# Performance work log

Hardware: AMD Instinct MI355X
Metric: run time of the kernel (lower is better)

Reference implementation:

```python
"""Conditioned hybrid decoder trunk: 4 layers of a causal hybrid stack.

Even layers: one combined input projection feeds two parallel head groups,
  A = LongNet-style dilated sliding-window attention, mixture of (window, dilation)
      pairs (128,1), (512,4), (2048,16), merged by softmax denominators, and
  B = Griffin RG-LRU recurrent branch (width-4 causal depthwise conv, block-diagonal
      gates, gated linear recurrence) multiplied by a GeLU gate branch.
  Outputs are concatenated and mapped by one output projection.
Odd layers: one combined input projection feeds
  C = sliding-window (128) grouped-query attention with learned per-head sinks,
      computed in banded 128-query blocks, and
  D = S5-style complex-diagonal MIMO state-space layer (ZOH, associative scan) + GLU.
  Outputs are concatenated and mapped by one output projection.
Every layer: RMSNorm pre-norm + adaLN shift/scale/gate from conditioning c for both the
mixer and the gated ConvFFN channel mixer (causal depthwise conv width 3). Final RMSNorm.

Inputs:  x (BATCH, SEQ, D_MODEL) f32, c (BATCH, D_MODEL) f32, positions (BATCH, SEQ) int32,
         plus all parameters (see setup_inputs).
Output:  (BATCH, SEQ, D_MODEL).
"""
import math
import jax, jax.numpy as jnp
from jax import lax

D_MODEL = 2048
BATCH = 4
SEQ = 2048
DEPTH = 4

N_EVEN = (DEPTH + 1) // 2
N_ODD = DEPTH // 2
BLOCK = 128
ROPE_THETA = 10000.0
NORM_EPS = 1e-6

A_HEAD_DIM = 128
A_HEADS = D_MODEL // 2 // A_HEAD_DIM
A_WIDTH = A_HEADS * A_HEAD_DIM
A_PATTERNS = ((128, 1), (512, 4), (2048, 16))
B_WIDTH = D_MODEL // 2
B_BLOCKS = 8
B_BLOCK_DIM = B_WIDTH // B_BLOCKS
B_CONV = 4
LRU_C = 8.0
EVEN_IN = 3 * A_WIDTH + 2 * B_WIDTH
EVEN_MIX = A_WIDTH + B_WIDTH

C_HEAD_DIM = 64
C_HEADS = D_MODEL // 2 // C_HEAD_DIM
C_KV_HEADS = C_HEADS // 8
C_GROUP = C_HEADS // C_KV_HEADS
C_WIDTH = C_HEADS * C_HEAD_DIM
C_KV_WIDTH = C_KV_HEADS * C_HEAD_DIM
C_WINDOW = 128
D_WIDTH = D_MODEL // 2
D_GROUP_DIM = 16
D_GROUPS = D_WIDTH // D_GROUP_DIM
D_STATE = 64
ODD_IN = C_WIDTH + 2 * C_KV_WIDTH + D_WIDTH
ODD_MIX = C_WIDTH + D_WIDTH

D_FF = ((8 * D_MODEL // 3 + 127) // 128) * 128
FFN_CONV = 3


F32 = jnp.float32


def rmsnorm(x, g):
    x32 = x.astype(F32)
    y = x32 * lax.rsqrt(jnp.mean(x32 * x32, axis=-1, keepdims=True) + NORM_EPS)
    return (y * g.astype(F32)).astype(x.dtype)


def modulate(h, shift, scale):
    return (h.astype(F32) * (1.0 + scale[:, None]) + shift[:, None]).astype(h.dtype)


def rope(x, positions):
    half = x.shape[-1] // 2
    inv = ROPE_THETA ** (-jnp.arange(half, dtype=F32) / half)
    ang = positions.astype(F32)[..., None] * inv
    cos, sin = jnp.cos(ang)[:, :, None, :], jnp.sin(ang)[:, :, None, :]
    x1, x2 = x[..., :half].astype(F32), x[..., half:].astype(F32)
    return jnp.concatenate([x1 * cos - x2 * sin, x2 * cos + x1 * sin], axis=-1)


def causal_dwconv(x, w, b):
    k, s = w.shape[0], x.shape[1]
    xp = jnp.pad(x, ((0, 0), (k - 1, 0), (0, 0)))
    out = b
    for i in range(k):
        out = out + w[i] * xp[:, i:i + s]
    return out


def linear_scan(a, b):
    def combine(l, r):
        al, bl = l
        ar, br = r
        return ar * al, ar * bl + br
    _, h = lax.associative_scan(combine, (a, b), axis=1)
    return h


def banded_window_attention(q, k, v, max_dist):
    '''Causal window softmax attention in banded query blocks.
    q: (N, R, L, Dh) (R query heads share one k/v head), k, v: (N, L, Dh).
    Query t attends keys t-max_dist .. t. Returns normalised output (N, R, L, Dh)
    and log-sum-exp of the scores (N, R, L).'''
    n, r, l, dh = q.shape
    blk = min(BLOCK, l)
    nb = l // blk
    pad = -(-max_dist // blk) * blk
    span = pad + blk
    kp = jnp.pad(k.astype(F32), ((0, 0), (pad, 0), (0, 0)))
    vp = jnp.pad(v.astype(F32), ((0, 0), (pad, 0), (0, 0)))
    idx = jnp.arange(nb)[:, None] * blk + jnp.arange(span)[None, :]
    kb, vb = kp[:, idx], vp[:, idx]
    qb = q.astype(F32).reshape(n, r, nb, blk, dh)
    s = jnp.einsum('nrbqd,nbkd->nrbqk', qb, kb) * (dh ** -0.5)
    qi = jnp.arange(blk)[:, None]
    kj = jnp.arange(span)[None, :]
    dist = qi + pad - kj
    kpos = jnp.arange(nb)[:, None, None] * blk + kj[None] - pad
    valid = (dist >= 0) & (dist <= max_dist) & (kpos >= 0)
    s = jnp.where(valid, s, -jnp.inf)
    m = jnp.max(s, axis=-1, keepdims=True)
    p = jnp.exp(s - m)
    den = jnp.sum(p, axis=-1)
    o = jnp.einsum('nrbqk,nbkd->nrbqd', p, vb) / den[..., None]
    lse = m[..., 0] + jnp.log(den)
    return o.reshape(n, r, l, dh), lse.reshape(n, r, l)


def dilated_window_attention(q, k, v):
    b, s, h, dh = q.shape
    outs, lses = [], []
    for window, dil in A_PATTERNS:
        l = s // dil
        def to_sub(t):
            return t.reshape(b, l, dil, h, dh).transpose(0, 2, 3, 1, 4).reshape(b * dil * h, l, dh)
        o, lse = banded_window_attention(to_sub(q)[:, None], to_sub(k), to_sub(v), window // dil)
        outs.append(o.reshape(b, dil, h, l, dh).transpose(0, 3, 1, 2, 4).reshape(b, s, h, dh))
        lses.append(lse.reshape(b, dil, h, l).transpose(0, 3, 1, 2).reshape(b, s, h))
    w = jax.nn.softmax(jnp.stack(lses, axis=0), axis=0)
    return jnp.einsum('pbsh,pbshd->bshd', w, jnp.stack(outs, axis=0))


def rg_lru(xb, conv_w, conv_b, ga_w, ga_b, gx_w, gx_b, lam):
    b, s, _ = xb.shape
    xc = causal_dwconv(xb.astype(F32), conv_w.astype(F32), conv_b.astype(F32))
    xh = xc.reshape(b, s, B_BLOCKS, B_BLOCK_DIM)
    r = jax.nn.sigmoid(jnp.einsum('bshi,hij->bshj', xh, ga_w.astype(F32)).reshape(b, s, B_WIDTH) + ga_b.astype(F32))
    i = jax.nn.sigmoid(jnp.einsum('bshi,hij->bshj', xh, gx_w.astype(F32)).reshape(b, s, B_WIDTH) + gx_b.astype(F32))
    log_a = -LRU_C * r * jax.nn.softplus(-lam.astype(F32))
    a = jnp.exp(log_a)
    mult = jnp.sqrt(-jnp.expm1(2.0 * log_a))
    return linear_scan(a, mult * (i * xc))


def sink_window_attention(q, k, v, sinks):
    b, s, _, dh = q.shape
    qg = q.reshape(b, s, C_KV_HEADS, C_GROUP, dh).transpose(0, 2, 3, 1, 4).reshape(b * C_KV_HEADS, C_GROUP, s, dh)
    kg = k.transpose(0, 2, 1, 3).reshape(b * C_KV_HEADS, s, dh)
    vg = v.transpose(0, 2, 1, 3).reshape(b * C_KV_HEADS, s, dh)
    o, lse = banded_window_attention(qg, kg, vg, C_WINDOW - 1)
    sink = sinks.astype(F32).reshape(1, C_KV_HEADS, C_GROUP, 1)
    keep = jax.nn.sigmoid(lse.reshape(b, C_KV_HEADS, C_GROUP, s) - sink)
    o = o.reshape(b, C_KV_HEADS, C_GROUP, s, dh) * keep[..., None]
    return o.transpose(0, 3, 1, 2, 4).reshape(b, s, C_WIDTH)


def s5_ssm(u, a_re, a_im, b_re, b_im, c_re, c_im, d_skip, log_dt, glu_w, glu_b):
    b, s, _ = u.shape
    u32 = u.astype(F32).reshape(b, s, D_GROUPS, D_GROUP_DIM)
    lam = lax.complex(a_re.astype(F32), a_im.astype(F32))
    dt = jnp.exp(log_dt.astype(F32))[:, None]
    a_bar = jnp.exp(lam * dt)
    b_mat = lax.complex(b_re.astype(F32), b_im.astype(F32))
    b_bar = ((a_bar - 1.0) / lam)[..., None] * b_mat
    bu = jnp.einsum('bsgc,gpc->bsgp', u32.astype(jnp.complex64), b_bar)
    state = linear_scan(jnp.broadcast_to(a_bar, bu.shape), bu)
    c_mat = lax.complex(c_re.astype(F32), c_im.astype(F32))
    y = jnp.einsum('bsgp,gcp->bsgc', state, c_mat).real + d_skip.astype(F32).reshape(D_GROUPS, D_GROUP_DIM) * u32
    z = jax.nn.gelu(y.reshape(b, s, D_WIDTH))
    return z * jax.nn.sigmoid(z @ glu_w.astype(F32) + glu_b.astype(F32))


def even_mixer(h, positions, w_in, conv_w, conv_b, ga_w, ga_b, gx_w, gx_b, lam, w_out):
    b, s, _ = h.shape
    proj = h @ w_in
    q, k, v, xb, yb = jnp.split(proj, [A_WIDTH, 2 * A_WIDTH, 3 * A_WIDTH, 3 * A_WIDTH + B_WIDTH], axis=-1)
    q = rope(q.reshape(b, s, A_HEADS, A_HEAD_DIM), positions)
    k = rope(k.reshape(b, s, A_HEADS, A_HEAD_DIM), positions)
    attn = dilated_window_attention(q, k, v.reshape(b, s, A_HEADS, A_HEAD_DIM)).reshape(b, s, A_WIDTH)
    lru = rg_lru(xb, conv_w, conv_b, ga_w, ga_b, gx_w, gx_b, lam) * jax.nn.gelu(yb.astype(F32))
    return jnp.concatenate([attn, lru], axis=-1).astype(h.dtype) @ w_out


def odd_mixer(h, positions, w_in, sinks, a_re, a_im, b_re, b_im, c_re, c_im, d_skip, log_dt, glu_w, glu_b, w_out):
    b, s, _ = h.shape
    proj = h @ w_in
    q, k, v, u = jnp.split(proj, [C_WIDTH, C_WIDTH + C_KV_WIDTH, C_WIDTH + 2 * C_KV_WIDTH], axis=-1)
    q = rope(q.reshape(b, s, C_HEADS, C_HEAD_DIM), positions)
    k = rope(k.reshape(b, s, C_KV_HEADS, C_HEAD_DIM), positions)
    attn = sink_window_attention(q, k, v.reshape(b, s, C_KV_HEADS, C_HEAD_DIM), sinks)
    ssm = s5_ssm(u, a_re, a_im, b_re, b_im, c_re, c_im, d_skip, log_dt, glu_w, glu_b)
    return jnp.concatenate([attn, ssm], axis=-1).astype(h.dtype) @ w_out


def conv_ffn(h, w_in, conv_w, conv_b, w_out):
    u = causal_dwconv((h @ w_in).astype(F32), conv_w.astype(F32), conv_b.astype(F32))
    g, v = jnp.split(u, 2, axis=-1)
    return (jax.nn.gelu(g) * v).astype(h.dtype) @ w_out


def setup_inputs(seed: int = 0) -> dict:
    key = jax.random.key(seed)
    ks = iter(jax.random.split(key, 48))

    def nrm(shape, scale):
        return scale * jax.random.normal(next(ks), shape, F32)

    def unif(shape, lo, hi):
        return jax.random.uniform(next(ks), shape, F32, lo, hi)

    x = nrm((BATCH, SEQ, D_MODEL), 1.0)
    c = nrm((BATCH, D_MODEL), 1.0)
    positions = (jax.random.randint(next(ks), (BATCH, 1), 0, 1024, dtype=jnp.int32)
                 + jnp.arange(SEQ, dtype=jnp.int32)[None, :])
    gate_offset = jnp.repeat(jnp.array([0.0, 0.0, 1.0, 0.0, 0.0, 1.0], F32), D_MODEL)
    ada_w = nrm((DEPTH, D_MODEL, 6 * D_MODEL), 0.1 * D_MODEL ** -0.5)
    ada_b = nrm((DEPTH, 6 * D_MODEL), 0.02) + gate_offset
    norm_mix = 1.0 + nrm((DEPTH, D_MODEL), 0.05)
    norm_ffn = 1.0 + nrm((DEPTH, D_MODEL), 0.05)
    norm_final = 1.0 + nrm((D_MODEL,), 0.05)

    ev_w_in = nrm((N_EVEN, D_MODEL, EVEN_IN), D_MODEL ** -0.5)
    ev_conv_w = nrm((N_EVEN, B_CONV, B_WIDTH), B_CONV ** -0.5)
    ev_conv_b = nrm((N_EVEN, B_WIDTH), 0.02)
    ev_gate_a_w = nrm((N_EVEN, B_BLOCKS, B_BLOCK_DIM, B_BLOCK_DIM), B_BLOCK_DIM ** -0.5)
    ev_gate_a_b = nrm((N_EVEN, B_WIDTH), 0.02)
    ev_gate_x_w = nrm((N_EVEN, B_BLOCKS, B_BLOCK_DIM, B_BLOCK_DIM), B_BLOCK_DIM ** -0.5)
    ev_gate_x_b = nrm((N_EVEN, B_WIDTH), 0.02)
    a_pow_c = unif((N_EVEN, B_WIDTH), 0.9, 0.999)
    a_base = a_pow_c ** (1.0 / LRU_C)
    ev_lambda = jnp.log(a_base) - jnp.log1p(-a_base)
    ev_w_out = nrm((N_EVEN, EVEN_MIX, D_MODEL), EVEN_MIX ** -0.5)

    od_w_in = nrm((N_ODD, D_MODEL, ODD_IN), D_MODEL ** -0.5)
    od_sinks = 3.0 + nrm((N_ODD, C_HEADS), 1.0)
    od_a_re = -0.5 + nrm((N_ODD, D_GROUPS, D_STATE), 0.01)
    od_a_im = math.pi * jnp.arange(D_STATE, dtype=F32) + nrm((N_ODD, D_GROUPS, D_STATE), 0.01)
    od_b_re = nrm((N_ODD, D_GROUPS, D_STATE, D_GROUP_DIM), (2.0 * D_GROUP_DIM) ** -0.5)
    od_b_im = nrm((N_ODD, D_GROUPS, D_STATE, D_GROUP_DIM), (2.0 * D_GROUP_DIM) ** -0.5)
    od_c_re = nrm((N_ODD, D_GROUPS, D_GROUP_DIM, D_STATE), (2.0 * D_STATE) ** -0.5)
    od_c_im = nrm((N_ODD, D_GROUPS, D_GROUP_DIM, D_STATE), (2.0 * D_STATE) ** -0.5)
    od_d = nrm((N_ODD, D_WIDTH), 0.5)
    od_log_dt = unif((N_ODD, D_GROUPS), math.log(1e-3), math.log(1e-1))
    od_glu_w = nrm((N_ODD, D_WIDTH, D_WIDTH), D_WIDTH ** -0.5)
    od_glu_b = nrm((N_ODD, D_WIDTH), 0.02)
    od_w_out = nrm((N_ODD, ODD_MIX, D_MODEL), ODD_MIX ** -0.5)

    ffn_w_in = nrm((DEPTH, D_MODEL, 2 * D_FF), D_MODEL ** -0.5)
    ffn_conv_w = nrm((DEPTH, FFN_CONV, 2 * D_FF), FFN_CONV ** -0.5)
    ffn_conv_b = nrm((DEPTH, 2 * D_FF), 0.02)
    ffn_w_out = nrm((DEPTH, D_FF, D_MODEL), D_FF ** -0.5)

    return {'x': x, 'c': c, 'positions': positions,
            'ada_w': ada_w, 'ada_b': ada_b, 'norm_mix': norm_mix, 'norm_ffn': norm_ffn, 'norm_final': norm_final,
            'ev_w_in': ev_w_in, 'ev_conv_w': ev_conv_w, 'ev_conv_b': ev_conv_b,
            'ev_gate_a_w': ev_gate_a_w, 'ev_gate_a_b': ev_gate_a_b, 'ev_gate_x_w': ev_gate_x_w, 'ev_gate_x_b': ev_gate_x_b,
            'ev_lambda': ev_lambda, 'ev_w_out': ev_w_out,
            'od_w_in': od_w_in, 'od_sinks': od_sinks, 'od_a_re': od_a_re, 'od_a_im': od_a_im,
            'od_b_re': od_b_re, 'od_b_im': od_b_im, 'od_c_re': od_c_re, 'od_c_im': od_c_im,
            'od_d': od_d, 'od_log_dt': od_log_dt, 'od_glu_w': od_glu_w, 'od_glu_b': od_glu_b, 'od_w_out': od_w_out,
            'ffn_w_in': ffn_w_in, 'ffn_conv_w': ffn_conv_w, 'ffn_conv_b': ffn_conv_b, 'ffn_w_out': ffn_w_out}


def reference(x, c, positions, ada_w, ada_b, norm_mix, norm_ffn, norm_final,
              ev_w_in, ev_conv_w, ev_conv_b, ev_gate_a_w, ev_gate_a_b, ev_gate_x_w, ev_gate_x_b, ev_lambda, ev_w_out,
              od_w_in, od_sinks, od_a_re, od_a_im, od_b_re, od_b_im, od_c_re, od_c_im, od_d, od_log_dt,
              od_glu_w, od_glu_b, od_w_out,
              ffn_w_in, ffn_conv_w, ffn_conv_b, ffn_w_out):
    cond = jax.nn.silu(c.astype(F32))
    for layer in range(DEPTH):
        mod = cond @ ada_w[layer].astype(F32) + ada_b[layer].astype(F32)
        sh1, sc1, g1, sh2, sc2, g2 = jnp.split(mod, 6, axis=-1)
        h = modulate(rmsnorm(x, norm_mix[layer]), sh1, sc1)
        if layer % 2 == 0:
            e = layer // 2
            y = even_mixer(h, positions, ev_w_in[e], ev_conv_w[e], ev_conv_b[e], ev_gate_a_w[e], ev_gate_a_b[e],
                           ev_gate_x_w[e], ev_gate_x_b[e], ev_lambda[e], ev_w_out[e])
        else:
            o = layer // 2
            y = odd_mixer(h, positions, od_w_in[o], od_sinks[o], od_a_re[o], od_a_im[o], od_b_re[o], od_b_im[o],
                          od_c_re[o], od_c_im[o], od_d[o], od_log_dt[o], od_glu_w[o], od_glu_b[o], od_w_out[o])
        x = x + (g1[:, None] * y.astype(F32)).astype(x.dtype)
        h = modulate(rmsnorm(x, norm_ffn[layer]), sh2, sc2)
        f = conv_ffn(h, ffn_w_in[layer], ffn_conv_w[layer], ffn_conv_b[layer], ffn_w_out[layer])
        x = x + (g2[:, None] * f.astype(F32)).astype(x.dtype)
    return rmsnorm(x, norm_final)
```

## Files before the change

kernel.hip:

```cpp
#include <hip/hip_runtime.h>
#include <cstdio>
#include <cstdint>
namespace pg8 {
#define PG8_LAS __attribute__((address_space(3)))
typedef unsigned short bf16_t;
typedef short bf16x8 __attribute__((ext_vector_type(8)));
typedef float f32x4 __attribute__((ext_vector_type(4)));
typedef unsigned u32x4 __attribute__((ext_vector_type(4)));
typedef unsigned u32x2 __attribute__((ext_vector_type(2)));
constexpr int BM = 256, BK = 64, HALF = 128, HTB = HALF * BK * 2  , STAGE_BYTES = 8 * HTB, NXCD = 8, WGM = 8;

__host__ __device__ __forceinline__ int lds_byte(int r, int c) { const int st = (r >> 4) * 2 + (c >> 5), rr = r & 15, cc = c & 31, ob = rr * 64 + cc * 2; return st * 1024 + (ob ^ (((ob >> 9) & 1) << 5)); }
__host__ __device__ __forceinline__ void stage_rc(int b, int& R, int& C) { const int st = b / 1024, sb = b % 1024, swz = sb ^ (((sb >> 9) & 1) << 5); R = (st >> 1) * 16 + swz / 64; C = (st & 1) * 32 + (swz % 64) / 2; }
__host__ __device__ __forceinline__ int perm32(int rho) { const int n = rho >> 4, i = rho & 15; return 8 * (i >> 2) + 4 * n + (i & 3); }

struct Unit { int pm, pn; };
struct Gemm { const bf16_t* A; const bf16_t* Bt; int M, N, K; };

struct StaticOrder {
    int nM, nN, nwg, G, c;
    __host__ __device__ void init(int M, int N, int G_, int c_) { nM = M / BM; nN = N / BM; nwg = nM * nN; G = G_; c = c_; }
    __host__ __device__ bool next(int i, Unit& u) const {
        const long L = (long)i * G + c; if (L >= nwg) return false;
        int wgid = (int)L; { const int q = nwg / NXCD, r = nwg % NXCD, xcd = wgid % NXCD, off = wgid / NXCD; wgid = (xcd < r ? xcd * (q + 1) : r * (q + 1) + (xcd - r) * q) + off; }
        const int nig = WGM * nN, gid = wgid / nig, fm = gid * WGM, gsz = (nM - fm) < WGM ? (nM - fm) : WGM;
        u.pm = fm + ((wgid % nig) % gsz); u.pn = (wgid % nig) / gsz; return true;
    }
    __device__ __forceinline__ void a_ready(const Unit&) const {}
    __device__ __forceinline__ void done(const Unit&) const {}
};

__device__ __forceinline__ unsigned cvt_pk_bf16(float lo, float hi) { unsigned r; asm volatile("v_cvt_pk_bf16_f32 %0, %1, %2" : "=v"(r) : "v"(lo), "v"(hi)); return r; }
__device__ __forceinline__ u32x4 pack8(const f32x4 a, const f32x4 b) { u32x4 w; w.x = cvt_pk_bf16(a[0], a[1]); w.y = cvt_pk_bf16(a[2], a[3]); w.z = cvt_pk_bf16(b[0], b[1]); w.w = cvt_pk_bf16(b[2], b[3]); return w; }
__device__ __forceinline__ float bf_lo(unsigned w) { return __uint_as_float(w << 16); }
__device__ __forceinline__ float bf_hi(unsigned w) { return __uint_as_float(w & 0xffff0000u); }
__device__ __forceinline__ float gelu_tanh(float x) {
    const float u = x * (0.7978845608f + 0.0356774081f * x * x);
    const float e = __builtin_amdgcn_exp2f(-2.885390082f * u);
    return x * __builtin_amdgcn_rcpf(1.0f + e);
}
__device__ __forceinline__ f32x4 gelu4(const f32x4 v) { return (f32x4){gelu_tanh(v[0]), gelu_tanh(v[1]), gelu_tanh(v[2]), gelu_tanh(v[3])}; }
__device__ __forceinline__ float sigmoidf_fast(float x) { return __builtin_amdgcn_rcpf(1.0f + __builtin_amdgcn_exp2f(-1.4426950409f * x)); }

__device__ __forceinline__ void build_rtab(const float* ssp, int row_base, PG8_LAS float* rtab, int wr, int wc, int fr, int fq) {
    const int t = (wr * 4 + wc) * 64 + fq * 16 + fr, row = t >> 1, hf = t & 1; const float* p = ssp + (size_t)(row_base + row) * 32 + 16 * hf;
    const f32x4 p0 = *(const f32x4*)p, p1 = *(const f32x4*)(p + 4), p2 = *(const f32x4*)(p + 8), p3 = *(const f32x4*)(p + 12);
    float s = (((p0[0] + p0[1]) + (p0[2] + p0[3])) + ((p1[0] + p1[1]) + (p1[2] + p1[3]))) + (((p2[0] + p2[1]) + (p2[2] + p2[3])) + ((p3[0] + p3[1]) + (p3[2] + p3[3])));
    s += __shfl_xor(s, 1);
    if (hf == 0) rtab[row] = rsqrtf(s * (1.0f / 2048.0f) + 1e-6f);
    asm volatile("s_waitcnt lgkmcnt(0)" ::: "memory"); __builtin_amdgcn_s_barrier(); asm volatile("" ::: "memory");
}

struct EpiStore {
    static constexpr bool PERM = true, AFTER_DRAIN = false;
    bf16_t* O; int ldc;
    __device__ __forceinline__ void operator()(const f32x4 (&acc)[2][2][4][2], const Unit& u, int wr, int wc, int fr, int fq) const {
        const int row0 = u.pm * BM + wr * 64 + fr, col0 = u.pn * BM + wc * 32 + 8 * fq;
#pragma unroll
        for (int ai = 0; ai < 2; ++ai)
#pragma unroll
            for (int m = 0; m < 4; ++m) { bf16_t* rowp = O + (size_t)(row0 + ai * HALF + m * 16) * ldc + col0;
#pragma unroll
                for (int bj = 0; bj < 2; ++bj) *(u32x4*)(rowp + bj * HALF) = pack8(acc[ai][bj][m][0], acc[ai][bj][m][1]); }
    }
};

struct EpiEvenIn {
    static constexpr bool PERM = true, AFTER_DRAIN = false;
    bf16_t *Q; const float *cosT, *sinT; float qscale; const float *ss, *cv; PG8_LAS float* rtab;
    __device__ __forceinline__ void operator()(const f32x4 (&acc)[2][2][4][2], const Unit& u, int wr, int wc, int fr, int fq) const {
        const int row0 = u.pm * BM + wr * 64 + fr;
        build_rtab(ss, u.pm * BM, rtab, wr, wc, fr, fq);
        f32x4 cv4[2][2];
#pragma unroll
        for (int bj = 0; bj < 2; ++bj)
#pragma unroll
            for (int n = 0; n < 2; ++n) cv4[bj][n] = *(const f32x4*)(cv + (size_t)(u.pm >> 3) * 5120 + u.pn * BM + bj * HALF + wc * 32 + 8 * fq + 4 * n);
        if (u.pn < 8) {
            bf16_t* dst = Q + (size_t)(u.pn >> 2) * (8u << 20); const float sc = (u.pn < 4) ? qscale : 1.0f;
            const int head = (u.pn & 3) * 2 + (wc >> 1), i0 = (wc & 1) * 32 + 8 * fq;
#pragma unroll
            for (int ai = 0; ai < 2; ++ai)
#pragma unroll
                for (int m = 0; m < 4; ++m) { const int row = row0 + ai * HALF + m * 16; const float rrm = rtab[wr * 64 + ai * HALF + m * 16 + fr];
                    const f32x4 c0 = *(const f32x4*)(cosT + (size_t)row * 64 + i0), c1 = *(const f32x4*)(cosT + (size_t)row * 64 + i0 + 4);
                    const f32x4 s0 = *(const f32x4*)(sinT + (size_t)row * 64 + i0), s1 = *(const f32x4*)(sinT + (size_t)row * 64 + i0 + 4);
                    const f32x4 a0 = acc[ai][0][m][0] * rrm + cv4[0][0], a1 = acc[ai][0][m][1] * rrm + cv4[0][1], b0 = acc[ai][1][m][0] * rrm + cv4[1][0], b1 = acc[ai][1][m][1] * rrm + cv4[1][1];
                    const f32x4 o10 = (a0 * c0 - b0 * s0) * sc, o11 = (a1 * c1 - b1 * s1) * sc, o20 = (b0 * c0 + a0 * s0) * sc, o21 = (b1 * c1 + a1 * s1) * sc;
                    bf16_t* rp = dst + (size_t)row * 1024 + head * 128 + i0;
                    *(u32x4*)(rp) = pack8(o10, o11); *(u32x4*)(rp + 64) = pack8(o20, o21); }
        } else {
            const int sel = (u.pn - 8) >> 2; bf16_t* dst = Q + (size_t)(u.pn >> 2) * (8u << 20); const int col0 = (u.pn & 3) * 256 + wc * 32 + 8 * fq;
#pragma unroll
            for (int ai = 0; ai < 2; ++ai)
#pragma unroll
                for (int m = 0; m < 4; ++m) { bf16_t* rowp = dst + (size_t)(row0 + ai * HALF + m * 16) * 1024 + col0; const float rrm = rtab[wr * 64 + ai * HALF + m * 16 + fr];
#pragma unroll
                    for (int bj = 0; bj < 2; ++bj) { f32x4 v0 = acc[ai][bj][m][0] * rrm + cv4[bj][0], v1 = acc[ai][bj][m][1] * rrm + cv4[bj][1];
                        if (sel == 2) { v0 = gelu4(v0); v1 = gelu4(v1); }
                        *(u32x4*)(rowp + bj * HALF) = pack8(v0, v1); } }
        }
    }
};

struct EpiOddIn {
    static constexpr bool PERM = true, AFTER_DRAIN = false;
    bf16_t *Q, *K, *V, *U; const float *cosT, *sinT; float qscale; const float *ss, *cv; PG8_LAS float* rtab;
    __device__ __forceinline__ void operator()(const f32x4 (&acc)[2][2][4][2], const Unit& u, int wr, int wc, int fr, int fq) const {
        const int row0 = u.pm * BM + wr * 64 + fr;
        build_rtab(ss, u.pm * BM, rtab, wr, wc, fr, fq);
        f32x4 cv4[2][2];
#pragma unroll
        for (int bj = 0; bj < 2; ++bj)
#pragma unroll
            for (int n = 0; n < 2; ++n) cv4[bj][n] = *(const f32x4*)(cv + (size_t)(u.pm >> 3) * 2304 + u.pn * BM + bj * HALF + wc * 32 + 8 * fq + 4 * n);
        if (u.pn < 4 || (u.pn == 4 && wc < 2)) {
            const bool isq = u.pn < 4; const float sc = isq ? qscale : 1.0f;
            bf16_t* dst = isq ? Q + (u.pn * 4 + wc) * 64 : K + wc * 64; const int pitch = isq ? 1024 : 128;
#pragma unroll
            for (int ai = 0; ai < 2; ++ai)
#pragma unroll
                for (int m = 0; m < 4; ++m) { const int row = row0 + ai * HALF + m * 16; const float rrm = rtab[wr * 64 + ai * HALF + m * 16 + fr];
                    const f32x4 c0 = *(const f32x4*)(cosT + (size_t)row * 32 + 8 * fq), c1 = *(const f32x4*)(cosT + (size_t)row * 32 + 8 * fq + 4);
                    const f32x4 s0 = *(const f32x4*)(sinT + (size_t)row * 32 + 8 * fq), s1 = *(const f32x4*)(sinT + (size_t)row * 32 + 8 * fq + 4);
                    const f32x4 a0 = acc[ai][0][m][0] * rrm + cv4[0][0], a1 = acc[ai][0][m][1] * rrm + cv4[0][1], b0 = acc[ai][1][m][0] * rrm + cv4[1][0], b1 = acc[ai][1][m][1] * rrm + cv4[1][1];
                    const f32x4 o10 = (a0 * c0 - b0 * s0) * sc, o11 = (a1 * c1 - b1 * s1) * sc, o20 = (b0 * c0 + a0 * s0) * sc, o21 = (b1 * c1 + a1 * s1) * sc;
                    bf16_t* rp = dst + (size_t)row * pitch + 8 * fq;
                    *(u32x4*)(rp) = pack8(o10, o11); *(u32x4*)(rp + 32) = pack8(o20, o21); }
        } else if (u.pn == 4) {
#pragma unroll
            for (int ai = 0; ai < 2; ++ai)
#pragma unroll
                for (int m = 0; m < 4; ++m) { bf16_t* rowp = V + (size_t)(row0 + ai * HALF + m * 16) * 128 + (wc - 2) * 32 + 8 * fq; const float rrm = rtab[wr * 64 + ai * HALF + m * 16 + fr];
#pragma unroll
                    for (int bj = 0; bj < 2; ++bj) *(u32x4*)(rowp + bj * 64) = pack8(acc[ai][bj][m][0] * rrm + cv4[bj][0], acc[ai][bj][m][1] * rrm + cv4[bj][1]); }
        } else {
            const int col0 = (u.pn - 5) * 256 + wc * 32 + 8 * fq;
#pragma unroll
            for (int ai = 0; ai < 2; ++ai)
#pragma unroll
                for (int m = 0; m < 4; ++m) { bf16_t* rowp = U + (size_t)(row0 + ai * HALF + m * 16) * 1024 + col0; const float rrm = rtab[wr * 64 + ai * HALF + m * 16 + fr];
#pragma unroll
                    for (int bj = 0; bj < 2; ++bj) *(u32x4*)(rowp + bj * HALF) = pack8(acc[ai][bj][m][0] * rrm + cv4[bj][0], acc[ai][bj][m][1] * rrm + cv4[bj][1]); }
        }
    }
};

struct EpiResid {
    static constexpr bool PERM = true, AFTER_DRAIN = false;
    const float* base; float* out; const float* gate; bf16_t* Hn; const float* gn; const float* scn; float* ssn;
    __device__ __forceinline__ void operator()(const f32x4 (&acc)[2][2][4][2], const Unit& u, int wr, int wc, int fr, int fq) const {
        const int row0 = u.pm * BM + wr * 64 + fr, col0 = u.pn * BM + wc * 32 + 8 * fq; const float* gp = gate + (size_t)(u.pm >> 3) * 12288 + col0;
        f32x4 gv[2][2], an[2][2];
#pragma unroll
        for (int bj = 0; bj < 2; ++bj)
#pragma unroll
            for (int n = 0; n < 2; ++n) { gv[bj][n] = *(const f32x4*)(gp + bj * HALF + n * 4);
                an[bj][n] = Hn ? *(const f32x4*)(gn + col0 + bj * HALF + n * 4) * (1.0f + *(const f32x4*)(scn + (size_t)(u.pm >> 3) * 12288 + col0 + bj * HALF + n * 4)) : (f32x4){0.f, 0.f, 0.f, 0.f}; }
#pragma unroll
        for (int ai = 0; ai < 2; ++ai)
#pragma unroll
            for (int m = 0; m < 4; ++m) { const int row = row0 + ai * HALF + m * 16; const size_t off = (size_t)row * 2048 + col0; float s2 = 0.f;
#pragma unroll
                for (int bj = 0; bj < 2; ++bj) { const f32x4 b0 = *(const f32x4*)(base + off + bj * HALF), b1 = *(const f32x4*)(base + off + bj * HALF + 4);
                    const f32x4 o0 = b0 + gv[bj][0] * acc[ai][bj][m][0], o1 = b1 + gv[bj][1] * acc[ai][bj][m][1];
                    *(f32x4*)(out + off + bj * HALF) = o0; *(f32x4*)(out + off + bj * HALF + 4) = o1;
                    if (Hn) { s2 += ((o0[0] * o0[0] + o0[1] * o0[1]) + (o0[2] * o0[2] + o0[3] * o0[3])) + ((o1[0] * o1[0] + o1[1] * o1[1]) + (o1[2] * o1[2] + o1[3] * o1[3]));
                        *(u32x4*)(Hn + off + bj * HALF) = pack8(o0 * an[bj][0], o1 * an[bj][1]); } }
                if (Hn) { s2 += __shfl_xor(s2, 16); s2 += __shfl_xor(s2, 32); if (fq == 0) ssn[(size_t)row * 32 + u.pn * 4 + wc] = s2; }
            }
    }
};

struct EpiGlu {
    static constexpr bool PERM = true, AFTER_DRAIN = false;
    const bf16_t* Z; bf16_t* MIX; const float* gb;
    __device__ __forceinline__ void operator()(const f32x4 (&acc)[2][2][4][2], const Unit& u, int wr, int wc, int fr, int fq) const {
        const int row0 = u.pm * BM + wr * 64 + fr, col0 = u.pn * BM + wc * 32 + 8 * fq;
        f32x4 bv[2][2];
#pragma unroll
        for (int bj = 0; bj < 2; ++bj)
#pragma unroll
            for (int n = 0; n < 2; ++n) bv[bj][n] = *(const f32x4*)(gb + col0 + bj * HALF + 4 * n);
#pragma unroll
        for (int ai = 0; ai < 2; ++ai)
#pragma unroll
            for (int m = 0; m < 4; ++m) { const size_t row = (size_t)(row0 + ai * HALF + m * 16);
#pragma unroll
                for (int bj = 0; bj < 2; ++bj) { const u32x4 zr = *(const u32x4*)(Z + row * 1024 + col0 + bj * HALF);
                    const f32x4 v0 = acc[ai][bj][m][0] + bv[bj][0], v1 = acc[ai][bj][m][1] + bv[bj][1];
                    const f32x4 z0 = (f32x4){bf_lo(zr.x), bf_hi(zr.x), bf_lo(zr.y), bf_hi(zr.y)}, z1 = (f32x4){bf_lo(zr.z), bf_hi(zr.z), bf_lo(zr.w), bf_hi(zr.w)};
                    const f32x4 o0 = (f32x4){z0[0] * sigmoidf_fast(v0[0]), z0[1] * sigmoidf_fast(v0[1]), z0[2] * sigmoidf_fast(v0[2]), z0[3] * sigmoidf_fast(v0[3])};
                    const f32x4 o1 = (f32x4){z1[0] * sigmoidf_fast(v1[0]), z1[1] * sigmoidf_fast(v1[1]), z1[2] * sigmoidf_fast(v1[2]), z1[3] * sigmoidf_fast(v1[3])};
                    *(u32x4*)(MIX + row * 2048 + 1024 + col0 + bj * HALF) = pack8(o0, o1); } }
    }
};

__device__ __forceinline__ float dpp_ror1(float v) { return __builtin_bit_cast(float, __builtin_amdgcn_update_dpp(0, __builtin_bit_cast(int, v), 0x121, 0xf, 0xf, false)); }
__device__ __forceinline__ float dpp_ror2(float v) { return __builtin_bit_cast(float, __builtin_amdgcn_update_dpp(0, __builtin_bit_cast(int, v), 0x122, 0xf, 0xf, false)); }
__device__ __forceinline__ float dpp_shr1(float old, float v) { return __builtin_bit_cast(float, __builtin_amdgcn_update_dpp(__builtin_bit_cast(int, old), __builtin_bit_cast(int, v), 0x111, 0xf, 0xf, false)); }
__device__ __forceinline__ float dpp_shr2(float old, float v) { return __builtin_bit_cast(float, __builtin_amdgcn_update_dpp(__builtin_bit_cast(int, old), __builtin_bit_cast(int, v), 0x112, 0xf, 0xf, false)); }
struct EpiFfnIn {
    static constexpr bool PERM = true, AFTER_DRAIN = false;
    bf16_t* ACT; float* halo_first; float* halo_last; const float* cw; const float* cb; PG8_LAS float* exch; const float *ss, *cv;
    __device__ __forceinline__ void operator()(f32x4 (&acc)[2][2][4][2], const Unit& u, int wr, int wc, int fr, int fq) const {
        asm volatile("" : "+v"(fr), "+v"(fq));
        const int jj0 = wc * 32 + 8 * fq, jcol = u.pn * 128 + jj0;
        build_rtab(ss, u.pm * BM, exch + 1536, wr, wc, fr, fq);
        {
            f32x4 cv4[2][2];
#pragma unroll
            for (int bj = 0; bj < 2; ++bj)
#pragma unroll
                for (int n = 0; n < 2; ++n) cv4[bj][n] = *(const f32x4*)(cv + (size_t)(u.pm >> 3) * 11008 + u.pn * BM + bj * HALF + jj0 + 4 * n);
#pragma unroll
            for (int ai = 0; ai < 2; ++ai)
#pragma unroll
                for (int m = 0; m < 4; ++m) { const float r = exch[1536 + ai * HALF + wr * 64 + m * 16 + fr];
#pragma unroll
                    for (int bj = 0; bj < 2; ++bj)
#pragma unroll
                        for (int n = 0; n < 2; ++n) acc[ai][bj][m][n] = acc[ai][bj][m][n] * r + cv4[bj][n]; }
        }
        if (fr >= 14) { const int r2 = fr - 14;
#pragma unroll
            for (int bj = 0; bj < 2; ++bj)
#pragma unroll
                for (int n = 0; n < 2; ++n) {
                    *(PG8_LAS f32x4*)(exch + ((wr * 2 + r2) * 2 + bj) * 128 + jj0 + 4 * n) = acc[0][bj][3][n];
                    if (wr == 0) *(PG8_LAS f32x4*)(exch + ((2 * 2 + r2) * 2 + bj) * 128 + jj0 + 4 * n) = acc[1][bj][3][n];
                    else *(f32x4*)(halo_last + ((size_t)(u.pm * 2 + r2) * 2 + bj) * 5504 + jcol + 4 * n) = acc[1][bj][3][n];
                } }
        if (wr == 0 && fr < 2) {
#pragma unroll
            for (int bj = 0; bj < 2; ++bj)
#pragma unroll
                for (int n = 0; n < 2; ++n) *(f32x4*)(halo_first + ((size_t)(u.pm * 2 + fr) * 2 + bj) * 5504 + jcol + 4 * n) = acc[0][bj][0][n]; }
        asm volatile("s_waitcnt lgkmcnt(0)" ::: "memory"); __builtin_amdgcn_s_barrier(); asm volatile("" ::: "memory");
        const bool seq_start = (u.pm & 7) == 0;
#pragma unroll
        for (int n = 0; n < 2; ++n) {
            f32x4 w0[2], w1[2], w2[2], bb[2];
#pragma unroll
            for (int bj = 0; bj < 2; ++bj) { const int col = bj * 5504 + jcol + 4 * n;
                w0[bj] = *(const f32x4*)(cw + col); w1[bj] = *(const f32x4*)(cw + 11008 + col); w2[bj] = *(const f32x4*)(cw + 22016 + col); bb[bj] = *(const f32x4*)(cb + col); }
#pragma unroll
            for (int ai = 0; ai < 2; ++ai) {
                f32x4 prev[2];
                const int slot = 2 * ai + wr - 1;
#pragma unroll
                for (int bj = 0; bj < 2; ++bj) prev[bj] = (slot >= 0) ? *(const PG8_LAS f32x4*)(exch + ((slot * 2 + (fr & 1)) * 2 + bj) * 128 + jj0 + 4 * n) : (f32x4){0.f, 0.f, 0.f, 0.f};
#pragma unroll
                for (int m = 0; m < 4; ++m) {
                    f32x4 cv[2];
#pragma unroll
                    for (int bj = 0; bj < 2; ++bj) { const f32x4 cur = acc[ai][bj][m][n]; f32x4 o;
#pragma unroll
                        for (int q = 0; q < 4; ++q) { const float um1 = dpp_shr1(dpp_ror1(prev[bj][q]), cur[q]), um2 = dpp_shr2(dpp_ror2(prev[bj][q]), cur[q]);
                            o[q] = bb[bj][q] + w0[bj][q] * um2 + w1[bj][q] * um1 + w2[bj][q] * cur[q]; }
                        cv[bj] = o; prev[bj] = cur; }
                    const f32x4 o0 = gelu4(cv[0]) * cv[1];
                    const bool skip = (ai == 0 && m == 0) && wr == 0 && fr < 2 && !seq_start;
                    if (!skip) { u32x2 w; w.x = cvt_pk_bf16(o0[0], o0[1]); w.y = cvt_pk_bf16(o0[2], o0[3]); *(u32x2*)(ACT + (size_t)(u.pm * BM + ai * HALF + wr * 64 + m * 16 + fr) * 5504 + jcol + 4 * n) = w; }
                }
            }
        }
    }
};
template <class Epi, class Sched, bool ALIGN_EPI = false, bool SP2 = false>
__device__ __forceinline__ void gemm_phase(PG8_LAS unsigned char* lds, const Gemm g, const Sched& S, const Epi& E, int tid_in) {
    int tid = tid_in; asm volatile("" : "+v"(tid));
    const int wid = __builtin_amdgcn_readfirstlane(tid >> 6), lane = tid & 63, wr = wid >> 2, wc = wid & 3, fr = lane & 15, fq = lane >> 4;
    const int K = g.K, nt = K / BK;
    unsigned voffA[2], voffB[2];
#pragma unroll
    for (int i = 0; i < 2; ++i) { int R, C; stage_rc(tid * 16 + i * 8192, R, C); const int Rb = Epi::PERM ? ((R & ~31) + perm32(R & 31)) : R;
        voffA[i] = (unsigned)(R * K + C) * 2u; voffB[i] = (unsigned)(Rb * K + C) * 2u; }
    const size_t kstep = (size_t)(BK * 2);
    const size_t hstep = (size_t)HALF * K * 2;
    const size_t tstep = 2 * hstep;
    const unsigned ldsw = (unsigned)wid * 1024u;
    const int aoff = lds_byte(wr * 64 + fr, fq * 8), boff = lds_byte(wc * 32 + fr, fq * 8);
#define PG8_SA(b, h) (((b) * 2 + (h)) * HTB)
#define PG8_SB(b, h) ((4 + (b) * 2 + (h)) * HTB)
#define PG8_STAGE(bufoff, gbase, voff) do { _Pragma("unroll") for (int _i = 0; _i < 2; ++_i) \
        __builtin_amdgcn_global_load_lds((const unsigned*)((const char*)(gbase) + (voff)[_i]), (PG8_LAS unsigned*)(lds + (bufoff) + ldsw + _i * 8192), 16, 0, 0); } while (0)
#define PG8_LDA(dst, b, h) do { _Pragma("unroll") for (int m = 0; m < 4; ++m) _Pragma("unroll") for (int k = 0; k < 2; ++k) dst[m][k] = *(const PG8_LAS bf16x8*)(lds + PG8_SA(b, h) + aoff + m * 2048 + k * 1024); } while (0)
#define PG8_LDB(dst, b, h) do { _Pragma("unroll") for (int n = 0; n < 2; ++n) _Pragma("unroll") for (int k = 0; k < 2; ++k) dst[n][k] = *(const PG8_LAS bf16x8*)(lds + PG8_SB(b, h) + boff + n * 2048 + k * 1024); } while (0)
#define PG8_MMA(ai, bj, At, Bt) do { __builtin_amdgcn_s_setprio(1); _Pragma("unroll") for (int m = 0; m < 4; ++m) _Pragma("unroll") for (int n = 0; n < 2; ++n) _Pragma("unroll") for (int k = 0; k < 2; ++k) \
        acc[ai][bj][m][n] = __builtin_amdgcn_mfma_f32_16x16x32_bf16(Bt[n][k], At[m][k], acc[ai][bj][m][n], 0, 0, 0); __builtin_amdgcn_s_setprio(0); } while (0)
#define PG8_WAIT_V(n) asm volatile("s_waitcnt vmcnt(" #n ")" ::: "memory")
#define PG8_WAIT_L(n) asm volatile("s_waitcnt lgkmcnt(" #n ")" ::: "memory")
#define PG8_BAR __builtin_amdgcn_s_barrier()
#define PG8_SCHED __builtin_amdgcn_sched_barrier(0)
    Unit cur, nxt; int ui = 0;
    if (!S.next(0, cur)) return;
    f32x4 acc[2][2][4][2];
#pragma unroll
    for (int a = 0; a < 2; ++a)
#pragma unroll
        for (int b = 0; b < 2; ++b)
#pragma unroll
            for (int m = 0; m < 4; ++m)
#pragma unroll
                for (int n = 0; n < 2; ++n) acc[a][b][m][n] = (f32x4){0.f, 0.f, 0.f, 0.f};
    bf16x8 At[4][2], B0[2][2], B1[2][2];
    const char* cA = (const char*)g.A + (size_t)cur.pm * tstep; const char* cB = (const char*)g.Bt + (size_t)cur.pn * tstep;
    S.a_ready(cur);
    if constexpr (SP2) {
        PG8_STAGE(PG8_SB(0, 0), cB, voffB); PG8_STAGE(PG8_SB(0, 1), cB + hstep, voffB); PG8_STAGE(PG8_SA(0, 0), cA, voffA); PG8_STAGE(PG8_SA(0, 1), cA + hstep, voffA);
        if (wr == 1) PG8_BAR;
        PG8_WAIT_V(2); PG8_BAR;
        PG8_STAGE(PG8_SB(1, 0), cB + kstep, voffB); PG8_STAGE(PG8_SA(1, 0), cA + kstep, voffA); PG8_STAGE(PG8_SB(1, 1), cB + hstep + kstep, voffB);
        PG8_WAIT_V(6); PG8_BAR;
    } else {
        PG8_STAGE(PG8_SB(0, 0), cB, voffB); PG8_STAGE(PG8_SA(0, 0), cA, voffA); PG8_STAGE(PG8_SB(0, 1), cB + hstep, voffB); PG8_STAGE(PG8_SA(0, 1), cA + hstep, voffA);
        if (wr == 1) PG8_BAR;
        PG8_WAIT_V(4); PG8_BAR;
        PG8_STAGE(PG8_SB(1, 0), cB + kstep, voffB); PG8_STAGE(PG8_SA(1, 0), cA + kstep, voffA); PG8_STAGE(PG8_SB(1, 1), cB + hstep + kstep, voffB);
        PG8_WAIT_V(6); PG8_BAR;
    }
    for (;;) {
        const bool has_next = S.next(ui + 1, nxt);
        const char* nA = has_next ? (const char*)g.A + (size_t)nxt.pm * tstep : cA; const char* nB = has_next ? (const char*)g.Bt + (size_t)nxt.pn * tstep : cB;
        for (int t = 0; t < nt; t += 2) {
            const bool last = (t == nt - 2);
            const char* a1 = cA + (size_t)(t + 1) * kstep;
            const char* a2 = last ? nA : cA + (size_t)(t + 2) * kstep; const char* b2 = last ? nB : cB + (size_t)(t + 2) * kstep;
            const char* a3 = a2 + kstep; const char* b3 = b2 + kstep;
            if (last && has_next) S.a_ready(nxt);
            if constexpr (SP2) {
            PG8_LDB(B0, 0, 0); PG8_LDB(B1, 0, 1); PG8_SCHED; PG8_LDA(At, 0, 0); PG8_STAGE(PG8_SA(1, 1), a1 + hstep, voffA);
            PG8_WAIT_V(8); PG8_WAIT_L(0); PG8_BAR; PG8_MMA(0, 0, At, B0); PG8_MMA(0, 1, At, B1); PG8_BAR; PG8_SCHED;
            PG8_LDA(At, 0, 1); PG8_STAGE(PG8_SB(0, 0), b2, voffB); PG8_STAGE(PG8_SB(0, 1), b2 + hstep, voffB); PG8_STAGE(PG8_SA(0, 0), a2, voffA);
            PG8_WAIT_V(8); PG8_WAIT_L(0); PG8_BAR; PG8_MMA(1, 0, At, B0); PG8_MMA(1, 1, At, B1); PG8_BAR; PG8_SCHED;
            PG8_LDB(B0, 1, 0); PG8_LDB(B1, 1, 1); PG8_SCHED; PG8_LDA(At, 1, 0); PG8_STAGE(PG8_SA(0, 1), a2 + hstep, voffA);
            PG8_WAIT_V(8); PG8_WAIT_L(0); PG8_BAR; PG8_MMA(0, 0, At, B0); PG8_MMA(0, 1, At, B1); PG8_BAR; PG8_SCHED;
            PG8_LDA(At, 1, 1); PG8_STAGE(PG8_SB(1, 0), b3, voffB); PG8_STAGE(PG8_SB(1, 1), b3 + hstep, voffB); PG8_STAGE(PG8_SA(1, 0), a3, voffA);
            PG8_WAIT_V(8); PG8_WAIT_L(0); PG8_BAR; PG8_MMA(1, 0, At, B0); PG8_MMA(1, 1, At, B1); PG8_BAR; PG8_SCHED;
            } else {
            PG8_LDB(B0, 0, 0); PG8_SCHED; PG8_LDA(At, 0, 0); PG8_STAGE(PG8_SA(1, 1), a1 + hstep, voffA);
            PG8_WAIT_L(8); PG8_BAR; PG8_WAIT_L(0); PG8_MMA(0, 0, At, B0); PG8_BAR; PG8_SCHED;
            PG8_LDB(B1, 0, 1); PG8_STAGE(PG8_SB(0, 0), b2, voffB);
            PG8_BAR; PG8_WAIT_L(0); PG8_MMA(0, 1, At, B1); PG8_BAR;
            PG8_LDA(At, 0, 1); PG8_STAGE(PG8_SA(0, 0), a2, voffA);
            PG8_BAR; PG8_WAIT_L(0); PG8_MMA(1, 0, At, B0); PG8_BAR; PG8_SCHED;
            PG8_STAGE(PG8_SB(0, 1), b2 + hstep, voffB);
            PG8_WAIT_V(6); PG8_BAR; PG8_MMA(1, 1, At, B1); PG8_BAR;
            PG8_LDB(B0, 1, 0); PG8_SCHED; PG8_LDA(At, 1, 0); PG8_STAGE(PG8_SA(0, 1), a2 + hstep, voffA);
            PG8_WAIT_L(8); PG8_BAR; PG8_WAIT_L(0); PG8_MMA(0, 0, At, B0); PG8_BAR; PG8_SCHED;
            PG8_LDB(B1, 1, 1); PG8_STAGE(PG8_SB(1, 0), b3, voffB);
            PG8_BAR; PG8_WAIT_L(0); PG8_MMA(0, 1, At, B1); PG8_BAR;
            PG8_LDA(At, 1, 1); PG8_STAGE(PG8_SA(1, 0), a3, voffA);
            PG8_BAR; PG8_WAIT_L(0); PG8_MMA(1, 0, At, B0); PG8_BAR; PG8_SCHED;
            PG8_STAGE(PG8_SB(1, 1), b3 + hstep, voffB);
            PG8_WAIT_V(6); PG8_BAR; PG8_MMA(1, 1, At, B1); PG8_BAR;
            }
        }
        if constexpr (ALIGN_EPI) { if (wr == 0) PG8_BAR; }
        if constexpr (!Epi::AFTER_DRAIN) { E(acc, cur, wr, wc, fr, fq); S.done(cur); }
        if (!has_next) break;
#pragma unroll
        for (int a = 0; a < 2; ++a)
#pragma unroll
            for (int b = 0; b < 2; ++b)
#pragma unroll
                for (int m = 0; m < 4; ++m)
#pragma unroll
                    for (int n = 0; n < 2; ++n) acc[a][b][m][n] = (f32x4){0.f, 0.f, 0.f, 0.f};
        cur = nxt; cA = nA; cB = nB; ++ui;
        if constexpr (ALIGN_EPI) { if (wr == 1) PG8_BAR; }
    }
    PG8_WAIT_V(0);
    if constexpr (!ALIGN_EPI) { if (wr == 0) PG8_BAR; }
    PG8_BAR;
    if constexpr (Epi::AFTER_DRAIN) { E.fused(acc, cur, wr, wc, fr, fq, lds, wid, lane); S.done(cur); }
#undef PG8_SA
#undef PG8_SB
#undef PG8_STAGE
#undef PG8_LDA
#undef PG8_LDB
#undef PG8_MMA
#undef PG8_WAIT_V
#undef PG8_WAIT_L
#undef PG8_BAR
#undef PG8_SCHED
}
}

constexpr int DM = 2048, NB = 4, SEQ = 2048, MT = NB * SEQ, NLAYER = 4;
constexpr int EVEN_IN = 5120, ODD_IN = 2304, DFF = 5504, DFF2 = 11008;
constexpr float LOG2E = 1.4426950408889634f;
constexpr float QSCALE_A = 0.08838834764831845f * LOG2E;
constexpr float QSCALE_C = 0.125f * LOG2E;
enum { I_X = 0, I_C, I_POS, I_ADA_W, I_ADA_B, I_NORM_MIX, I_NORM_FFN, I_NORM_FINAL,
       I_EV_W_IN, I_EV_CONV_W, I_EV_CONV_B, I_EV_GA_W, I_EV_GA_B, I_EV_GX_W, I_EV_GX_B, I_EV_LAMBDA, I_EV_W_OUT,
       I_OD_W_IN, I_OD_SINKS, I_OD_A_RE, I_OD_A_IM, I_OD_B_RE, I_OD_B_IM, I_OD_C_RE, I_OD_C_IM, I_OD_D, I_OD_LOG_DT, I_OD_GLU_W, I_OD_GLU_B, I_OD_W_OUT,
       I_FFN_W_IN, I_FFN_CONV_W, I_FFN_CONV_B, I_FFN_W_OUT, N_INPUTS };
constexpr size_t MiB = 1u << 20;
constexpr size_t WS_CTL = 0, CTL_ZERO_BYTES = 2 * MiB;
constexpr size_t WS_SS = 516 * MiB;
constexpr size_t WS_CVEC = 524288;
constexpr int CV_EVIN = 0, CV_ODIN = 2 * 4 * 5120, CV_FFIN = CV_ODIN + 2 * 4 * 2304;
constexpr int CV_TOTAL = CV_FFIN + 4 * 4 * 11008;
constexpr size_t WS_CVPART = 526 * MiB;
constexpr size_t WS_MOD = 11 * MiB;
constexpr size_t WS_COSA = 2 * MiB, WS_SINA = 4 * MiB, WS_COSC = 6 * MiB, WS_SINC = 7 * MiB;
constexpr size_t WS_S5T = 8 * MiB;
constexpr size_t WS_WGATE = 10 * MiB;
constexpr size_t WS_W_EVIN = 12 * MiB, WS_W_EVOUT = 52 * MiB, WS_W_ODIN = 68 * MiB, WS_W_ODOUT = 86 * MiB, WS_W_GLU = 102 * MiB, WS_W_FFIN = 106 * MiB, WS_W_FFOUT = 278 * MiB;
constexpr size_t WS_H = 364 * MiB, WS_MIX = 396 * MiB, WS_Q = 428 * MiB, WS_K = 444 * MiB, WS_V = 460 * MiB, WS_XB = 476 * MiB, WS_YB = 492 * MiB;
constexpr size_t WS_XC = 508 * MiB, WS_LA = 540 * MiB, WS_LB = 572 * MiB, WS_UFF = 604 * MiB, WS_ACT = 776 * MiB, WS_END = 862 * MiB;
constexpr size_t WS_HALO_F = 508 * MiB, WS_HALO_L = 512 * MiB;
constexpr int CW_BAR = 4096;
constexpr int RING_BYTES = 131072, LDSCTL_OFF = 143360, LDS_BYTES = 147456;

#define GAS __attribute__((address_space(1)))
#define LAS __attribute__((address_space(3)))
typedef unsigned short bf16;
typedef float f32x4 __attribute__((ext_vector_type(4)));
typedef float f32x2 __attribute__((ext_vector_type(2)));
typedef unsigned u32x4 __attribute__((ext_vector_type(4)));
typedef unsigned u32x2 __attribute__((ext_vector_type(2)));
#define LDS_WAIT() asm volatile("s_waitcnt lgkmcnt(0)" ::: "memory")
using pg8::cvt_pk_bf16; using pg8::bf_lo; using pg8::bf_hi; using pg8::gelu_tanh;
__device__ __forceinline__ float wave_sum(float v) {
#pragma unroll
    for (int o = 1; o < 64; o <<= 1) v += __shfl_xor(v, o);
    return v;
}
__device__ __forceinline__ unsigned short f2bf(float f) { return (unsigned short)(cvt_pk_bf16(f, 0.f) & 0xffffu); }
__device__ __forceinline__ float bf2f(unsigned short b) { return __uint_as_float(((unsigned)b) << 16); }

struct Params { const float* in[N_INPUTS]; float* out; unsigned char* ws; int lo, hi, li, pad; };
typedef const __attribute__((address_space(4))) Params* KP;
#define KPREF(P, kp0) KP kp_ = (kp0); asm volatile("" : "+s"(kp_)); const __attribute__((address_space(4))) Params& P = *kp_
#define PHASE_IDS() int tid = kwave_ * 64 + (int)__builtin_amdgcn_mbcnt_hi(~0u, __builtin_amdgcn_mbcnt_lo(~0u, 0u)); asm volatile("" : "+v"(tid)); const int lane = tid & 63, wave = __builtin_amdgcn_readfirstlane(tid >> 6); int bx = blockIdx.x; asm volatile("" : "+s"(bx)); const int G = gridDim.x; (void)lane; (void)wave; (void)G
#define XB_TMO      128
#define XB_XCNT(j)  (256  + 64 * (j))
#define XB_XSUB(j)  (1280 + 64 * (j))
#define XB_XGEN(j)  (2304 + 64 * (j))
#define XB_TOP      3328
#define XB_TOPGEN   3392
#define XCD_BAR_WORDS 3456
#define XB_SPIN_CAP (1u << 18)
#define LAS __attribute__((address_space(3)))

__device__ __forceinline__ unsigned xb_ld(unsigned* p)              { return __hip_atomic_load(p, __ATOMIC_RELAXED, __HIP_MEMORY_SCOPE_AGENT); }
__device__ __forceinline__ unsigned xb_add(unsigned* p, unsigned v) { return __hip_atomic_fetch_add(p, v, __ATOMIC_RELAXED, __HIP_MEMORY_SCOPE_AGENT); }
__device__ __forceinline__ unsigned xb_xcc_id() { return (unsigned)__builtin_amdgcn_s_getreg((3 << 11) | 20) & 0xFu; }
#define XB_SPIN(cond, bar) do { unsigned _sp = 0; while (cond) { __builtin_amdgcn_s_sleep(1); \
    if ((++_sp & 255u) == 0u) { if (xb_ld(&(bar)[XB_TMO])) break; if (_sp > XB_SPIN_CAP) { atomicAdd(&(bar)[XB_TMO], 1u); break; } } } } while (0)

struct XcdBarrier {
    unsigned* bar; unsigned x; unsigned w0;
    volatile LAS unsigned* st;
};

__device__ __forceinline__ XcdBarrier xcd_barrier_post(unsigned* bar, volatile LAS unsigned* st) {
    XcdBarrier b; b.bar = bar; b.x = xb_xcc_id(); b.st = st;
    if (threadIdx.x == 0) (void)xb_add(&bar[XB_XCNT(b.x)], 1u);
    b.w0 = 0u;
    return b;
}
__device__ __forceinline__ void xcd_barrier_complete(unsigned* bar, unsigned x, unsigned& nloc, unsigned& nx) {
    const unsigned G = gridDim.x * gridDim.y * gridDim.z;
    unsigned sum, cnt, mine, sp = 0u;
    for (;;) {
        sum = 0u; cnt = 0u; mine = 0u;
#pragma unroll
        for (unsigned j = 0; j < 16; ++j) { const unsigned c = xb_ld(&bar[XB_XCNT(j)]); sum += c; cnt += (c > 0u) ? 1u : 0u; mine = (j == x) ? c : mine; }
        if (sum == G) break;
        __builtin_amdgcn_s_sleep(1);
        if ((++sp & 255u) == 0u) { if (xb_ld(&bar[XB_TMO])) break; if (sp > XB_SPIN_CAP) { atomicAdd(&bar[XB_TMO], 1u); break; } }
    }
    nloc = mine > 0u ? mine : 1u; nx = cnt > 0u ? cnt : 1u;
}

__device__ __forceinline__ void xcd_barrier(const XcdBarrier& b) {
    asm volatile("s_waitcnt vmcnt(0)" ::: "memory");
    __syncthreads();
    if (b.w0 != 0u && __builtin_amdgcn_mbcnt_hi(~0u, __builtin_amdgcn_mbcnt_lo(~0u, 0u)) == 0u) {
        unsigned* bar = b.bar;
        __builtin_amdgcn_s_waitcnt(0);
        unsigned nloc = b.st[0], nx = b.st[1];
        if (nloc == 0u) { xcd_barrier_complete(bar, b.x, nloc, nx); b.st[0] = nloc; b.st[1] = nx; }
        const unsigned old = xb_add(&bar[XB_XSUB(b.x)], 1u);
        const unsigned gen = old / nloc;
        if (old + 1u == (gen + 1u) * nloc) {
            __builtin_amdgcn_fence(__ATOMIC_RELEASE, "agent");
            asm volatile("s_waitcnt vmcnt(0)" ::: "memory");
            const unsigned og = xb_add(&bar[XB_TOP], 1u);
            const unsigned tg = og / nx;
            if (og + 1u == (tg + 1u) * nx) xb_add(&bar[XB_TOPGEN], 1u);
            else XB_SPIN(xb_ld(&bar[XB_TOPGEN]) == tg, bar);
            __builtin_amdgcn_fence(__ATOMIC_ACQUIRE, "agent");
            xb_add(&bar[XB_XGEN(b.x)], 1u);
            asm volatile("s_waitcnt vmcnt(0)" ::: "memory");
        } else {
            XB_SPIN(xb_ld(&bar[XB_XGEN(b.x)]) == gen, bar);
            __builtin_amdgcn_fence(__ATOMIC_ACQUIRE, "agent");
            asm volatile("s_waitcnt vmcnt(0)" ::: "memory");
        }
    }
    __syncthreads();
}

__device__ __forceinline__ void phase_ada(KP kp0, int kwave_, LAS unsigned char* lds) { KPREF(P, kp0); PHASE_IDS();
    LAS float* cond = (LAS float*)lds;
    LAS float* part = (LAS float*)(lds + 32768);
    const float* c = P.in[I_C];
    for (int i = tid; i < NB * DM; i += 512) { const float v = c[i]; cond[i] = v / (1.0f + __expf(-v)); }
    __syncthreads();
    float* mod = (float*)(P.ws + WS_MOD);
    for (int item = bx; item < 192; item += G) {
        const int l = item / 48, ng = item % 48;
        const float* W = P.in[I_ADA_W] + (size_t)l * DM * 12288 + (size_t)(wave * 256) * 12288 + ng * 256 + lane * 4;
        f32x4 a0 = {0.f, 0.f, 0.f, 0.f}, a1 = a0, a2 = a0, a3 = a0;
#pragma unroll 8
        for (int k = 0; k < 256; ++k) {
            const f32x4 w = *(const f32x4*)(W + (size_t)k * 12288); const int kk = wave * 256 + k;
            a0 += cond[kk] * w; a1 += cond[2048 + kk] * w; a2 += cond[4096 + kk] * w; a3 += cond[6144 + kk] * w;
        }
        LAS float* pp = part + wave * 1024 + lane * 4;
        *(LAS f32x4*)(pp) = a0; *(LAS f32x4*)(pp + 256) = a1; *(LAS f32x4*)(pp + 512) = a2; *(LAS f32x4*)(pp + 768) = a3;
        __syncthreads();
        for (int o = tid; o < 1024; o += 512) {
            float s = 0.f;
#pragma unroll
            for (int w = 0; w < 8; ++w) s += part[w * 1024 + o];
            const int b = o >> 8, cc = o & 255;
            mod[(size_t)(l * 4 + b) * 12288 + ng * 256 + cc] = s + P.in[I_ADA_B][l * 12288 + ng * 256 + cc];
        }
        __syncthreads();
    }
}

__constant__ int TRJOBS[7][8] = {
    {I_EV_W_IN, 2048, 5120, 2, 1, 12, CV_EVIN, 0}, {I_EV_W_OUT, 2048, 2048, 2, 0, 52, -1, 0}, {I_OD_W_IN, 2048, 2304, 2, 2, 68, CV_ODIN, 1}, {I_OD_W_OUT, 2048, 2048, 2, 0, 86, -1, 0},
    {I_OD_GLU_W, 1024, 1024, 2, 0, 102, -1, 0}, {I_FFN_W_IN, 2048, 11008, 4, 3, 106, CV_FFIN, 2}, {I_FFN_W_OUT, 5504, 2048, 4, 0, 278, -1, 0} };
__device__ __forceinline__ int cmap(int type, int n) {
    if (type == 1) { if (n >= 2048) return n; const int tile = n >> 8, j = n & 255, bj = j >> 7, jj = j & 127; return tile * 256 + (jj >> 6) * 128 + bj * 64 + (jj & 63); }
    if (type == 2) {
        if (n >= 1280) return n;
        if (n < 1024) { const int tile = n >> 8, j = n & 255, bj = j >> 7, jj = j & 127; return tile * 256 + (jj >> 5) * 64 + bj * 32 + (jj & 31); }
        const int j = n - 1024, bj = j >> 7, jj = j & 127; if (jj < 64) return 1024 + (jj >> 5) * 64 + bj * 32 + (jj & 31); return 1152 + bj * 64 + (jj - 64);
    }
    if (type == 3) { const int tile = n >> 8, j = n & 255; return (j >> 7) * 5504 + tile * 128 + (j & 127); }
    return n;
}
__device__ __forceinline__ void tr_item(const float* W, int K, int N, bf16* WT, int k0, int c0a, int c0b, int dstr0, LAS float* scr, int lane, float* cv, const float* sh) {
    const int csrc = ((lane & 8) ? c0b : c0a) + (lane & 7) * 4, cl = (lane & 15) * 4;
#pragma unroll
    for (int i = 0; i < 16; ++i) { const int kk = 4 * i + (lane >> 4); const f32x4 v = *(const f32x4*)(W + (size_t)(k0 + kk) * N + csrc);
        LAS float* d = scr + kk * 65 + cl; d[0] = v[0]; d[1] = v[1]; d[2] = v[2]; d[3] = v[3]; }
    LDS_WAIT(); asm volatile("" ::: "memory");
    const int c = lane & 7;
#pragma unroll
    for (int j = 0; j < 8; ++j) { const int n = (lane >> 3) + 8 * j; const LAS float* s = scr + (8 * c) * 65 + n;
        u32x4 o; o.x = cvt_pk_bf16(s[0 * 65], s[1 * 65]); o.y = cvt_pk_bf16(s[2 * 65], s[3 * 65]); o.z = cvt_pk_bf16(s[4 * 65], s[5 * 65]); o.w = cvt_pk_bf16(s[6 * 65], s[7 * 65]);
        *(u32x4*)(WT + (size_t)(dstr0 + n) * K + k0 + 8 * c) = o; }
    if (cv) { float a0 = 0.f, a1 = 0.f, a2 = 0.f, a3 = 0.f;
#pragma unroll 16
        for (int k = 0; k < 64; ++k) { const float w = scr[k * 65 + lane]; a0 += sh[k0 + k] * w; a1 += sh[12288 + k0 + k] * w; a2 += sh[2 * 12288 + k0 + k] * w; a3 += sh[3 * 12288 + k0 + k] * w; }
        cv[dstr0 + lane] = a0; cv[N + dstr0 + lane] = a1; cv[2 * N + dstr0 + lane] = a2; cv[3 * N + dstr0 + lane] = a3; }
    LDS_WAIT(); asm volatile("" ::: "memory");
}
__device__ __forceinline__ void sincos_rev(double ang, float& s, float& c) {
    double rev = ang * 0.15915494309189535; rev -= floor(rev); const float fr = (float)rev;
    s = __builtin_amdgcn_sinf(fr); c = __builtin_amdgcn_cosf(fr);
}
__device__ __forceinline__ void phase_prep(KP kp0, int kwave_, LAS unsigned char* lds) { KPREF(P, kp0); PHASE_IDS();
    LAS float* scr = (LAS float*)(lds + wave * 16640);
    const int gw = bx * 8 + wave, NGW = G * 8;
    const float* mod = (const float*)(P.ws + WS_MOD); float* cvpart = (float*)(P.ws + WS_CVPART);
    int total = 0;
#pragma unroll
    for (int q = 0; q < 7; ++q) total += TRJOBS[q][3] * (TRJOBS[q][1] / 64) * (TRJOBS[q][2] / 64);
    for (int it = gw; it < total; it += NGW) {
        int r = it, j = 0;
#pragma unroll
        for (int q = 0; q < 6; ++q) { const int cnt = TRJOBS[q][3] * (TRJOBS[q][1] / 64) * (TRJOBS[q][2] / 64); if (j == q && r >= cnt) { r -= cnt; j = q + 1; } }
        const int K = TRJOBS[j][1], N = TRJOBS[j][2], per = (K / 64) * (N / 64), li = r / per, rr = r % per, nblk = N / 64, kb = rr / nblk, nb = rr % nblk, cvo = TRJOBS[j][6], sel = TRJOBS[j][7];
        const float* src = P.in[TRJOBS[j][0]] + (size_t)li * K * N;
        bf16* dst = (bf16*)(P.ws + (size_t)TRJOBS[j][5] * MiB) + (size_t)li * K * N;
        const int layer = sel == 0 ? 2 * li : (sel == 1 ? 2 * li + 1 : li);
        tr_item(src, K, N, dst, 64 * kb, cmap(TRJOBS[j][4], 64 * nb), cmap(TRJOBS[j][4], 64 * nb + 32), 64 * nb, scr, lane,
                cvo >= 0 ? cvpart + ((size_t)kb * CV_TOTAL + cvo + (size_t)li * 4 * N) : nullptr, mod + (size_t)layer * 4 * 12288 + (sel == 2 ? 3 * DM : 0));
    }
    for (int it = gw; it < 64; it += NGW) { const int mat = it >> 1, kb = it & 1, gate = mat & 1, eb = mat >> 1;
#pragma unroll
        for (int nb = 0; nb < 2; ++nb)
            tr_item(P.in[gate ? I_EV_GX_W : I_EV_GA_W] + (size_t)eb * 16384, 128, 128, (bf16*)(P.ws + WS_WGATE) + ((size_t)eb * 256 + gate * 128) * 128, 64 * kb, 64 * nb, 64 * nb + 32, 64 * nb, scr, lane, nullptr, nullptr); }
    const int gt = bx * 512 + tid, NT = G * 512;
    const int* pos = (const int*)P.in[I_POS];
    float* cosA = (float*)(P.ws + WS_COSA); float* sinA = (float*)(P.ws + WS_SINA); float* cosC = (float*)(P.ws + WS_COSC); float* sinC = (float*)(P.ws + WS_SINC);
    for (int idx = gt; idx < MT * 64; idx += NT) { const int row = idx >> 6, i = idx & 63;
        const double inv = exp2(-(double)i * (13.287712379549449 / 64.0)); float s, c; sincos_rev((double)pos[row] * inv, s, c); cosA[idx] = c; sinA[idx] = s; }
    for (int idx = gt; idx < MT * 32; idx += NT) { const int row = idx >> 5, i = idx & 31;
        const double inv = exp2(-(double)i * (13.287712379549449 / 32.0)); float s, c; sincos_rev((double)pos[row] * inv, s, c); cosC[idx] = c; sinC[idx] = s; }
    for (int idx = gt; idx < 2 * 64 * 64; idx += NT) { const int o = idx >> 12, g = (idx >> 6) & 63;
        const float are = P.in[I_OD_A_RE][idx], aim = P.in[I_OD_A_IM][idx], dt = expf(P.in[I_OD_LOG_DT][o * 64 + g]);
        const float er = expf(are * dt); float s, c; sincos_rev((double)aim * (double)dt, s, c);
        const float abr = er * c, abi = er * s, xr = abr - 1.0f, xi = abi, den = 1.0f / (are * are + aim * aim);
        const float cr = (xr * are + xi * aim) * den, ci = (xi * are - xr * aim) * den;
        f32x2* abar = (f32x2*)(P.ws + WS_S5T + (size_t)o * MiB); f32x2* bbar = (f32x2*)(P.ws + WS_S5T + (size_t)o * MiB + 65536);
        abar[idx & 4095] = (f32x2){abr, abi};
#pragma unroll
        for (int cc = 0; cc < 16; ++cc) { const float br = P.in[I_OD_B_RE][(size_t)idx * 16 + cc], bi = P.in[I_OD_B_IM][(size_t)idx * 16 + cc];
            bbar[(size_t)(idx & 4095) * 16 + cc] = (f32x2){cr * br - ci * bi, cr * bi + ci * br}; }
    }
}

__device__ __forceinline__ void phase_norm0(KP kp0, int kwave_) { KPREF(P, kp0); PHASE_IDS();
    const float* x = P.in[I_X]; const float* gwt = P.in[I_NORM_MIX];
    const float* modl = (const float*)(P.ws + WS_MOD);
    bf16* H = (bf16*)(P.ws + WS_H); float* ss = (float*)(P.ws + WS_SS);
    const int gw = bx * 8 + wave, NGW = G * 8;
    for (int row = gw; row < MT; row += NGW) {
        const f32x4* xr = (const f32x4*)(x + (size_t)row * DM) + lane;
        f32x4 v[8]; float s2 = 0.f;
#pragma unroll
        for (int j = 0; j < 8; ++j) { v[j] = xr[64 * j]; s2 += (v[j][0] * v[j][0] + v[j][1] * v[j][1]) + (v[j][2] * v[j][2] + v[j][3] * v[j][3]); }
        s2 = wave_sum(s2); if (lane < 32) ss[(size_t)row * 32 + lane] = lane == 0 ? s2 : 0.f;
        const float* sc = modl + (size_t)(row >> 11) * 12288 + DM;
        u32x2* o8 = (u32x2*)(H + (size_t)row * DM) + lane;
#pragma unroll
        for (int j = 0; j < 8; ++j) { const int col = (lane + 64 * j) * 4;
            const f32x4 y = v[j] * *(const f32x4*)(gwt + col) * (1.0f + *(const f32x4*)(sc + col));
            u32x2 w; w.x = cvt_pk_bf16(y[0], y[1]); w.y = cvt_pk_bf16(y[2], y[3]); o8[64 * j] = w; }
    }
    { const float* cvpart = (const float*)(P.ws + WS_CVPART); float* cvec = (float*)(P.ws + WS_CVEC);
      for (int i = bx * 512 + tid; i < CV_TOTAL; i += G * 512) { float s = 0.f;
#pragma unroll 8
          for (int kb = 0; kb < 32; ++kb) s += cvpart[(size_t)kb * CV_TOTAL + i];
          cvec[i] = s; } }
}
__device__ __forceinline__ void phase_final(KP kp0, int kwave_) { KPREF(P, kp0); PHASE_IDS();
    const float* gwt = P.in[I_NORM_FINAL];
    const int gw = bx * 8 + wave, NGW = G * 8;
    for (int row = gw; row < MT; row += NGW) {
        f32x4* xr = (f32x4*)(P.out + (size_t)row * DM) + lane;
        f32x4 v[8]; float ss = 0.f;
#pragma unroll
        for (int j = 0; j < 8; ++j) { v[j] = xr[64 * j]; ss += (v[j][0] * v[j][0] + v[j][1] * v[j][1]) + (v[j][2] * v[j][2] + v[j][3] * v[j][3]); }
        const float rstd = rsqrtf(wave_sum(ss) * (1.0f / DM) + 1e-6f);
#pragma unroll
        for (int j = 0; j < 8; ++j) { const int col = (lane + 64 * j) * 4; xr[64 * j] = v[j] * rstd * *(const f32x4*)(gwt + col); }
    }
}

__device__ __forceinline__ void phase_attn_a_naive(KP kp0, int kwave_) { KPREF(P, kp0); PHASE_IDS();
    const bf16* Q = (const bf16*)(P.ws + WS_Q); const bf16* K = (const bf16*)(P.ws + WS_K); const bf16* V = (const bf16*)(P.ws + WS_V); bf16* MIX = (bf16*)(P.ws + WS_MIX);
    const int gw = bx * 8 + wave, NGW = G * 8;
    for (int task = gw; task < MT * 8; task += NGW) {
        const int h = task & 7, row = task >> 3, b = row >> 11, t = row & 2047;
        const unsigned qw = *(const unsigned*)(Q + (size_t)row * 1024 + h * 128 + 2 * lane); const float q0 = bf_lo(qw), q1 = bf_hi(qw);
        float m = -INFINITY, l = 0.f, o0 = 0.f, o1 = 0.f;
        for (int pat = 0; pat < 3; ++pat) { const int dil = pat == 0 ? 1 : (pat == 1 ? 4 : 16);
            for (int j = 0; j <= 128; ++j) { const int tk = t - dil * j; if (tk < 0) break;
                const size_t kr = (size_t)(b * SEQ + tk) * 1024 + h * 128 + 2 * lane;
                const unsigned kw = *(const unsigned*)(K + kr), vw = *(const unsigned*)(V + kr);
                const float s = wave_sum(q0 * bf_lo(kw) + q1 * bf_hi(kw));
                const float mn = fmaxf(m, s), corr = exp2f(m - mn), p = exp2f(s - mn);
                l = l * corr + p; o0 = o0 * corr + p * bf_lo(vw); o1 = o1 * corr + p * bf_hi(vw); m = mn; } }
        const float inv = 1.0f / l;
        *(unsigned*)(MIX + (size_t)row * 2048 + h * 128 + 2 * lane) = cvt_pk_bf16(o0 * inv, o1 * inv);
    }
}
__device__ __forceinline__ void phase_attn_c_naive(KP kp0, int kwave_, int o_idx) { KPREF(P, kp0); PHASE_IDS();
    const bf16* Q = (const bf16*)(P.ws + WS_Q); const bf16* K = (const bf16*)(P.ws + WS_K); const bf16* V = (const bf16*)(P.ws + WS_V); bf16* MIX = (bf16*)(P.ws + WS_MIX);
    const int gw = bx * 8 + wave, NGW = G * 8;
    for (int task = gw; task < MT * 16; task += NGW) {
        const int h = task & 15, row = task >> 4, b = row >> 11, t = row & 2047, kvh = h >> 3;
        const float q = bf2f(Q[(size_t)row * 1024 + h * 64 + lane]);
        float m = -INFINITY, l = 0.f, o = 0.f;
        for (int tk = (t >= 127 ? t - 127 : 0); tk <= t; ++tk) {
            const size_t kr = (size_t)(b * SEQ + tk) * 128 + kvh * 64 + lane;
            const float s = wave_sum(q * bf2f(K[kr]));
            const float mn = fmaxf(m, s), corr = exp2f(m - mn), p = exp2f(s - mn);
            l = l * corr + p; o = o * corr + p * bf2f(V[kr]); m = mn; }
        const float sk = P.in[I_OD_SINKS][o_idx * 16 + h] * LOG2E;
        MIX[(size_t)row * 2048 + h * 64 + lane] = f2bf(o / (l + exp2f(sk - m)));
    }
}
__device__ __forceinline__ void phase_lru1_naive(KP kp0, int kwave_, int e) { KPREF(P, kp0); PHASE_IDS();
    const bf16* XB = (const bf16*)(P.ws + WS_XB); float* XC = (float*)(P.ws + WS_XC);
    const float* cw = P.in[I_EV_CONV_W] + (size_t)e * 4 * 1024; const float* cb = P.in[I_EV_CONV_B] + e * 1024;
    const int gt = bx * 512 + tid, NT = G * 512;
    for (int idx = gt; idx < MT * 1024; idx += NT) { const int row = idx >> 10, c = idx & 1023, t = row & 2047;
        float acc = cb[c];
#pragma unroll
        for (int i = 0; i < 4; ++i) { const int tt = t - 3 + i; if (tt >= 0) acc += cw[i * 1024 + c] * bf2f(XB[(size_t)(row - 3 + i) * 1024 + c]); }
        XC[idx] = acc; }
}
__device__ __forceinline__ void phase_lru2_naive(KP kp0, int kwave_, int e) { KPREF(P, kp0); PHASE_IDS();
    const float* XC = (const float*)(P.ws + WS_XC); float* LA = (float*)(P.ws + WS_LA); float* LB = (float*)(P.ws + WS_LB);
    const int gt = bx * 512 + tid, NT = G * 512;
    for (int idx = gt; idx < MT * 1024; idx += NT) { const int row = idx >> 10, c = idx & 1023, blk = c >> 7, j = c & 127;
        const float* xr = XC + (size_t)row * 1024 + blk * 128;
        const float* wa = P.in[I_EV_GA_W] + (size_t)((e * 8 + blk) * 128) * 128 + j; const float* wx = P.in[I_EV_GX_W] + (size_t)((e * 8 + blk) * 128) * 128 + j;
        float sa = P.in[I_EV_GA_B][e * 1024 + c], sx = P.in[I_EV_GX_B][e * 1024 + c];
#pragma unroll 8
        for (int i = 0; i < 128; ++i) { const float xv = xr[i]; sa += xv * wa[i * 128]; sx += xv * wx[i * 128]; }
        const float r = 1.0f / (1.0f + expf(-sa)), ig = 1.0f / (1.0f + expf(-sx));
        const float sp = log1pf(expf(-P.in[I_EV_LAMBDA][e * 1024 + c]));
        const float log_a = -8.0f * r * sp, a = expf(log_a), mult = sqrtf(-expm1f(2.0f * log_a));
        LA[idx] = a; LB[idx] = mult * ig * xr[j]; }
}
__device__ __forceinline__ void phase_lru3_naive(KP kp0, int kwave_) { KPREF(P, kp0); PHASE_IDS();
    const float* LA = (const float*)(P.ws + WS_LA); const float* LB = (const float*)(P.ws + WS_LB); const bf16* YB = (const bf16*)(P.ws + WS_YB); bf16* MIX = (bf16*)(P.ws + WS_MIX);
    if (wave != 0) return;
    for (int task = bx; task < 64; task += G) { const int b = task >> 4, c = (task & 15) * 64 + lane;
        float h = 0.f;
#pragma unroll 8
        for (int t = 0; t < SEQ; ++t) { const size_t idx = (size_t)(b * SEQ + t) * 1024 + c;
            h = LA[idx] * h + LB[idx];
            MIX[(size_t)(b * SEQ + t) * 2048 + 1024 + c] = f2bf(h * bf2f(YB[idx])); } }
}
__device__ __forceinline__ void phase_s5_naive(KP kp0, int kwave_, int o_idx) { KPREF(P, kp0); PHASE_IDS();
    const bf16* U = (const bf16*)(P.ws + WS_XB); bf16* Z = (bf16*)(P.ws + WS_YB);
    if (wave != 0) return;
    for (int bg = bx; bg < 256; bg += G) { const int b = bg >> 6, g = bg & 63;
        const f32x2 ab = ((const f32x2*)(P.ws + WS_S5T + (size_t)o_idx * MiB))[g * 64 + lane];
        const f32x2* bbp = (const f32x2*)(P.ws + WS_S5T + (size_t)o_idx * MiB + 65536) + (size_t)(g * 64 + lane) * 16;
        f32x2 bb[16]; float cre[16], cim[16], dsk[16];
#pragma unroll
        for (int c = 0; c < 16; ++c) { bb[c] = bbp[c];
            cre[c] = P.in[I_OD_C_RE][((size_t)(o_idx * 64 + g) * 16 + c) * 64 + lane]; cim[c] = P.in[I_OD_C_IM][((size_t)(o_idx * 64 + g) * 16 + c) * 64 + lane];
            dsk[c] = P.in[I_OD_D][o_idx * 1024 + g * 16 + c]; }
        float hr = 0.f, hi = 0.f;
        for (int t = 0; t < SEQ; ++t) { const size_t row = (size_t)(b * SEQ + t);
            const u32x4 u0 = *(const u32x4*)(U + row * 1024 + g * 16), u1 = *(const u32x4*)(U + row * 1024 + g * 16 + 8);
            float u[16] = {bf_lo(u0.x), bf_hi(u0.x), bf_lo(u0.y), bf_hi(u0.y), bf_lo(u0.z), bf_hi(u0.z), bf_lo(u0.w), bf_hi(u0.w),
                           bf_lo(u1.x), bf_hi(u1.x), bf_lo(u1.y), bf_hi(u1.y), bf_lo(u1.z), bf_hi(u1.z), bf_lo(u1.w), bf_hi(u1.w)};
            float bur = 0.f, bui = 0.f;
#pragma unroll
            for (int c = 0; c < 16; ++c) { bur += u[c] * bb[c][0]; bui += u[c] * bb[c][1]; }
            const float nr = ab[0] * hr - ab[1] * hi + bur, ni = ab[0] * hi + ab[1] * hr + bui; hr = nr; hi = ni;
            float zo = 0.f;
#pragma unroll
            for (int c = 0; c < 16; ++c) { const float y = wave_sum(hr * cre[c] - hi * cim[c]) + dsk[c] * u[c]; const float z = gelu_tanh(y); zo = (lane == c) ? z : zo; }
            if (lane < 16) Z[row * 1024 + g * 16 + lane] = f2bf(zo); }
    }
}
__device__ __forceinline__ void ffn_fix_panel(const float* hf, const float* hl, bf16* ACT, const float* cw, const float* cb, int pm, int tid) {
    if ((pm & 7) == 0) return;
    for (int idx = tid; idx < 2 * DFF; idx += 512) { const int j = idx % DFF, rr = idx / DFF;
        float o[2];
#pragma unroll
        for (int bj = 0; bj < 2; ++bj) { const int col = bj * DFF + j;
            const float l0 = hl[((size_t)((pm - 1) * 2 + 0) * 2 + bj) * DFF + j], l1 = hl[((size_t)((pm - 1) * 2 + 1) * 2 + bj) * DFF + j];
            const float f0 = hf[((size_t)(pm * 2 + 0) * 2 + bj) * DFF + j], f1 = hf[((size_t)(pm * 2 + 1) * 2 + bj) * DFF + j];
            const float um2 = rr == 0 ? l0 : l1, um1 = rr == 0 ? l1 : f0, u0 = rr == 0 ? f0 : f1;
            o[bj] = cb[col] + cw[col] * um2 + cw[DFF2 + col] * um1 + cw[2 * DFF2 + col] * u0; }
        ACT[(size_t)(pm * 256 + rr) * DFF + j] = f2bf(gelu_tanh(o[0]) * o[1]); }
}

typedef short s16x4 __attribute__((ext_vector_type(4)));
typedef short bf16x8v __attribute__((ext_vector_type(8)));
typedef float f32x16 __attribute__((ext_vector_type(16)));
__device__ __forceinline__ unsigned offb(unsigned row, unsigned ch) { return 256u * row + 16u * (ch ^ (((row & 3u) << 2) | ((row >> 2) & 3u))); }
constexpr int ATT_TILE_BYTES = 64 * 256, ATT_BUF_BYTES = 2 * ATT_TILE_BYTES;
__device__ __forceinline__ bf16x8v cat8(const s16x4 a, const s16x4 b) { return (bf16x8v){a[0], a[1], a[2], a[3], b[0], b[1], b[2], b[3]}; }

template <int MODE>
__device__ __forceinline__ void phase_attn(KP kp0, int kwave_, LAS unsigned char* lds, int o_idx) { KPREF(P, kp0); PHASE_IDS();
    constexpr int NKS = MODE == 0 ? 8 : 4;
    constexpr int NDT = MODE == 0 ? 4 : 2;
    constexpr int NH = 1;
    const bf16* Q = (const bf16*)(P.ws + WS_Q); const bf16* K = (const bf16*)(P.ws + WS_K); const bf16* V = (const bf16*)(P.ws + WS_V); bf16* MIX = (bf16*)(P.ws + WS_MIX);
    const int r = lane & 31, hh = lane >> 5, q4 = (lane & 15) >> 2, p4 = lane & 3, blk = (lane >> 4) & 1;
    unsigned kaddr[NKS], vaddr[2][NDT];
    { const unsigned x = ((r & 3u) << 2) | ((r >> 2) & 3u);
#pragma unroll
      for (int s = 0; s < NKS; ++s) kaddr[s] = 256u * r + 16u * (((unsigned)(2 * s + hh)) ^ x);
#pragma unroll
      for (int t = 0; t < 2; ++t)
#pragma unroll
        for (int c = 0; c < NDT; ++c) { const unsigned row = 8u * t + 4u * hh + q4, ch = 4u * c + 2u * blk + (p4 >> 1);
            vaddr[t][c] = 256u * row + 16u * (ch ^ (((row & 3u) << 2) | ((row >> 2) & 3u))) + 8u * (p4 & 1); } }
    const int nunits = MODE == 0 ? 256 : 512;
    for (int unit = bx; unit < nunits; unit += G) {
        int b, head0, q0, kt0, kt1; size_t kvbase; int kvpitch; unsigned kx = 0u;
        if (MODE == 0) { const int qb = 7 - (unit >> 5), bh = unit & 31; b = bh >> 3; head0 = bh & 7; q0 = qb * 256; kt0 = 0; kt1 = qb * 4 + 3; kvbase = (size_t)b * SEQ * 1024 + head0 * 128; kvpitch = 1024; }
        else { b = unit >> 7; const int kvh = (unit >> 6) & 1; kx = 128u * kvh; q0 = (unit & 63) * 32; head0 = 8 * kvh + wave; kt0 = (q0 >= 127 ? q0 - 127 : 0) >> 6; kt1 = (q0 + 31) >> 6; kvbase = (size_t)b * SEQ * 128; kvpitch = 128; }
        const int qw0 = MODE == 0 ? q0 + 32 * wave : q0;
        const int tq = qw0 + r;
        const size_t qrow = (size_t)b * SEQ + tq;
        bf16x8v qf[NH][NKS];
#pragma unroll
        for (int hd = 0; hd < NH; ++hd)
#pragma unroll
            for (int s = 0; s < NKS; ++s) qf[hd][s] = *(const bf16x8v*)(Q + qrow * 1024 + (MODE == 0 ? head0 * 128 : (head0 + hd) * 64) + 16 * s + 8 * hh);
        f32x16 O[NH][NDT]; float m[NH], l[NH];
#pragma unroll
        for (int hd = 0; hd < NH; ++hd) { m[hd] = -1e30f; l[hd] = 0.f;
#pragma unroll
            for (int c = 0; c < NDT; ++c)
#pragma unroll
                for (int i = 0; i < 16; ++i) O[hd][c][i] = 0.f; }
        const int srow = tid >> 4, sch = tid & 15;
        const unsigned soff0 = offb(srow, sch), soff1 = offb(srow + 32, sch);
        u32x4 kreg[2], vreg[2];
        { const size_t g0 = kvbase + (size_t)(kt0 * 64 + srow) * kvpitch + sch * 8, g1 = g0 + (size_t)32 * kvpitch;
          kreg[0] = *(const u32x4*)(K + g0); kreg[1] = *(const u32x4*)(K + g1); vreg[0] = *(const u32x4*)(V + g0); vreg[1] = *(const u32x4*)(V + g1); }
        __syncthreads();
        *(LAS u32x4*)(lds + soff0) = kreg[0]; *(LAS u32x4*)(lds + soff1) = kreg[1];
        *(LAS u32x4*)(lds + ATT_TILE_BYTES + soff0) = vreg[0]; *(LAS u32x4*)(lds + ATT_TILE_BYTES + soff1) = vreg[1];
        __syncthreads();
        for (int kt = kt0; kt <= kt1; ++kt) {
            const int cur = (kt - kt0) & 1;
            LAS unsigned char* kb_ = lds + cur * ATT_BUF_BYTES; LAS unsigned char* vb_ = kb_ + ATT_TILE_BYTES;
            if (kt < kt1) { const size_t g0 = kvbase + (size_t)((kt + 1) * 64 + srow) * kvpitch + sch * 8, g1 = g0 + (size_t)32 * kvpitch;
                kreg[0] = *(const u32x4*)(K + g0); kreg[1] = *(const u32x4*)(K + g1); vreg[0] = *(const u32x4*)(V + g0); vreg[1] = *(const u32x4*)(V + g1); }
            if (64 * kt <= qw0 + 31) {
                const int dq = tq - 64 * kt - 4 * hh;
#pragma unroll
                for (int hd = 0; hd < NH; ++hd) {
                    f32x16 S[2];
#pragma unroll
                    for (int kb = 0; kb < 2; ++kb) {
#pragma unroll
                        for (int i = 0; i < 16; ++i) S[kb][i] = 0.f;
#pragma unroll
                        for (int s = 0; s < NKS; ++s) { const bf16x8v kf = *(const LAS bf16x8v*)(kb_ + (kaddr[s] ^ kx) + kb * 8192); S[kb] = __builtin_amdgcn_mfma_f32_32x32x16_bf16(kf, qf[hd][s], S[kb], 0, 0, 0); }
                    }
                    float w[2][16]; float tmax = -INFINITY;
#pragma unroll
                    for (int kb = 0; kb < 2; ++kb)
#pragma unroll
                        for (int i = 0; i < 16; ++i) { const int d = dq - (kb * 32 + (i & 3) + 8 * (i >> 2));
                            if (MODE == 0) { const int cnt = (d <= 128 ? 1 : 0) + (((d & 3) == 0 && d <= 512) ? 1 : 0) + ((d & 15) == 0 ? 1 : 0); w[kb][i] = (d >= 0) ? (float)cnt : 0.f; }
                            else w[kb][i] = (d >= 0 && d <= 127) ? 1.f : 0.f;
                            S[kb][i] = (w[kb][i] > 0.f) ? S[kb][i] : -INFINITY; tmax = fmaxf(tmax, S[kb][i]); }
                    tmax = fmaxf(tmax, __shfl_xor(tmax, 32));
                    const float mn = fmaxf(m[hd], tmax), corr = __builtin_amdgcn_exp2f(m[hd] - mn); m[hd] = mn;
                    float ps = 0.f;
#pragma unroll
                    for (int kb = 0; kb < 2; ++kb)
#pragma unroll
                        for (int i = 0; i < 16; ++i) { const float pv = w[kb][i] * __builtin_amdgcn_exp2f(S[kb][i] - mn); S[kb][i] = pv; ps += pv; }
                    l[hd] = l[hd] * corr + ps;
#pragma unroll
                    for (int c = 0; c < NDT; ++c)
#pragma unroll
                        for (int i = 0; i < 16; ++i) O[hd][c][i] *= corr;
#pragma unroll
                    for (int kb = 0; kb < 2; ++kb)
#pragma unroll
                        for (int s2 = 0; s2 < 2; ++s2) {
                            bf16x8v pf; { const unsigned a0 = cvt_pk_bf16(S[kb][8 * s2 + 0], S[kb][8 * s2 + 1]), a1 = cvt_pk_bf16(S[kb][8 * s2 + 2], S[kb][8 * s2 + 3]),
                                                         a2 = cvt_pk_bf16(S[kb][8 * s2 + 4], S[kb][8 * s2 + 5]), a3 = cvt_pk_bf16(S[kb][8 * s2 + 6], S[kb][8 * s2 + 7]);
                                pf = __builtin_bit_cast(bf16x8v, (u32x4){a0, a1, a2, a3}); }
#pragma unroll
                            for (int c = 0; c < NDT; ++c) {
                                const s16x4 v0 = __builtin_amdgcn_ds_read_tr16_b64_v4i16((LAS s16x4*)(vb_ + (vaddr[0][c] ^ kx) + 256 * (32 * kb + 16 * s2)));
                                const s16x4 v1 = __builtin_amdgcn_ds_read_tr16_b64_v4i16((LAS s16x4*)(vb_ + (vaddr[1][c] ^ kx) + 256 * (32 * kb + 16 * s2)));
                                O[hd][c] = __builtin_amdgcn_mfma_f32_32x32x16_bf16(cat8(v0, v1), pf, O[hd][c], 0, 0, 0); }
                        }
                }
            }
            if (kt < kt1) { LAS unsigned char* nb_ = lds + (cur ^ 1) * ATT_BUF_BYTES;
                *(LAS u32x4*)(nb_ + soff0) = kreg[0]; *(LAS u32x4*)(nb_ + soff1) = kreg[1];
                *(LAS u32x4*)(nb_ + ATT_TILE_BYTES + soff0) = vreg[0]; *(LAS u32x4*)(nb_ + ATT_TILE_BYTES + soff1) = vreg[1]; }
            __syncthreads();
        }
#pragma unroll
        for (int hd = 0; hd < NH; ++hd) {
            float lt = l[hd] + __shfl_xor(l[hd], 32);
            if (MODE == 1) lt += __builtin_amdgcn_exp2f(P.in[I_OD_SINKS][o_idx * 16 + head0 + hd] * LOG2E - m[hd]);
            const float inv = 1.0f / lt;
            bf16* orow = MIX + qrow * 2048 + (MODE == 0 ? head0 * 128 : (head0 + hd) * 64);
#pragma unroll
            for (int c = 0; c < NDT; ++c)
#pragma unroll
                for (int g4 = 0; g4 < 4; ++g4) { u32x2 o; o.x = cvt_pk_bf16(O[hd][c][4 * g4 + 0] * inv, O[hd][c][4 * g4 + 1] * inv); o.y = cvt_pk_bf16(O[hd][c][4 * g4 + 2] * inv, O[hd][c][4 * g4 + 3] * inv);
                    *(u32x2*)(orow + 32 * c + 8 * g4 + 4 * hh) = o; }
        }
    }
}

__device__ __forceinline__ void phase_s5(KP kp0, int kwave_, LAS unsigned char* lds, int o_idx) { KPREF(P, kp0); PHASE_IDS();
    const bf16* U = (const bf16*)(P.ws + WS_XB); bf16* Z = (bf16*)(P.ws + WS_YB);
    LAS unsigned char* uL = lds;
    LAS unsigned char* hL = lds + 65536 + wave * 8704;
    LAS float* eL = (LAS float*)(lds + 65536 + 8 * 8704);
    const int r = lane & 31, hh = lane >> 5;
    for (int bg = bx; bg < 256; bg += G) { const int b = bg >> 6, g = bg & 63;
        __syncthreads();
#pragma unroll
        for (int j = 0; j < 8; ++j) { const int n = tid + 512 * j, row = n >> 1, hf = n & 1;
            *(LAS u32x4*)(uL + row * 32 + hf * 16) = *(const u32x4*)(U + (size_t)(b * SEQ + row) * 1024 + g * 16 + hf * 8); }
        const f32x2 ab = ((const f32x2*)(P.ws + WS_S5T + (size_t)o_idx * MiB))[g * 64 + lane];
        const f32x2* bbp = (const f32x2*)(P.ws + WS_S5T + (size_t)o_idx * MiB + 65536) + (size_t)(g * 64 + lane) * 16;
        f32x2 bb[16];
#pragma unroll
        for (int c = 0; c < 16; ++c) bb[c] = bbp[c];
        __syncthreads();
        const int t0 = wave * 256;
        float hr = 0.f, hi = 0.f;
#define S5_STEP(t) { const u32x4 u0 = *(const LAS u32x4*)(uL + (t) * 32), u1 = *(const LAS u32x4*)(uL + (t) * 32 + 16); \
            const float uf[16] = {bf_lo(u0.x), bf_hi(u0.x), bf_lo(u0.y), bf_hi(u0.y), bf_lo(u0.z), bf_hi(u0.z), bf_lo(u0.w), bf_hi(u0.w), bf_lo(u1.x), bf_hi(u1.x), bf_lo(u1.y), bf_hi(u1.y), bf_lo(u1.z), bf_hi(u1.z), bf_lo(u1.w), bf_hi(u1.w)}; \
            float bur = 0.f, bui = 0.f; _Pragma("unroll") for (int c = 0; c < 16; ++c) { bur += uf[c] * bb[c][0]; bui += uf[c] * bb[c][1]; } \
            const float nr = ab[0] * hr - ab[1] * hi + bur, ni = ab[0] * hi + ab[1] * hr + bui; hr = nr; hi = ni; }
        for (int t = t0; t < t0 + 256; ++t) S5_STEP(t)
        eL[(wave * 64 + lane) * 2] = hr; eL[(wave * 64 + lane) * 2 + 1] = hi;
        float pr = ab[0], pi = ab[1];
#pragma unroll
        for (int q = 0; q < 8; ++q) { const float nr = pr * pr - pi * pi, ni = 2.f * pr * pi; pr = nr; pi = ni; }
        __syncthreads();
        hr = 0.f; hi = 0.f;
        for (int w = 0; w < wave; ++w) { const float er = eL[(w * 64 + lane) * 2], ei = eL[(w * 64 + lane) * 2 + 1]; const float nr = pr * hr - pi * hi + er, ni = pr * hi + pi * hr + ei; hr = nr; hi = ni; }
        bf16x8v cf[8];
#pragma unroll
        for (int s = 0; s < 8; ++s) { u32x4 w4 = {0u, 0u, 0u, 0u};
            if (r < 16) { const float* cp = P.in[s < 4 ? I_OD_C_RE : I_OD_C_IM] + ((size_t)(o_idx * 64 + g) * 16 + r) * 64 + 16 * (s & 3) + 8 * hh; const float sg = s < 4 ? 1.f : -1.f;
                const f32x4 c0 = *(const f32x4*)cp, c1 = *(const f32x4*)(cp + 4);
                w4.x = cvt_pk_bf16(sg * c0[0], sg * c0[1]); w4.y = cvt_pk_bf16(sg * c0[2], sg * c0[3]); w4.z = cvt_pk_bf16(sg * c1[0], sg * c1[1]); w4.w = cvt_pk_bf16(sg * c1[2], sg * c1[3]); }
            cf[s] = __builtin_bit_cast(bf16x8v, w4); }
        const float dsk = r < 16 ? P.in[I_OD_D][o_idx * 1024 + g * 16 + r] : 0.f;
        for (int tb = 0; tb < 8; ++tb) {
            for (int tt = 0; tt < 32; ++tt) { const int t = t0 + tb * 32 + tt; S5_STEP(t)
                *(LAS unsigned short*)(hL + tt * 272 + lane * 2) = f2bf(hr); *(LAS unsigned short*)(hL + tt * 272 + 128 + lane * 2) = f2bf(hi); }
            f32x16 Y;
#pragma unroll
            for (int i = 0; i < 16; ++i) Y[i] = 0.f;
#pragma unroll
            for (int s = 0; s < 8; ++s) { const bf16x8v af = *(const LAS bf16x8v*)(hL + r * 272 + 32 * s + 16 * hh); Y = __builtin_amdgcn_mfma_f32_32x32x16_bf16(af, cf[s], Y, 0, 0, 0); }
            if (r < 16) {
#pragma unroll
                for (int i = 0; i < 16; ++i) { const int t = t0 + tb * 32 + (i & 3) + 8 * (i >> 2) + 4 * hh;
                    const float uv = bf2f(*(const LAS unsigned short*)(uL + t * 32 + r * 2));
                    Z[(size_t)(b * SEQ + t) * 1024 + g * 16 + r] = f2bf(gelu_tanh(Y[i] + dsk * uv)); }
            }
        }
#undef S5_STEP
    }
}

__device__ __forceinline__ void phase_lru(KP kp0, int kwave_, LAS unsigned char* lds, int e) { KPREF(P, kp0); PHASE_IDS();
    const bf16* XB = (const bf16*)(P.ws + WS_XB); const bf16* YB = (const bf16*)(P.ws + WS_YB); bf16* MIX = (bf16*)(P.ws + WS_MIX);
    LAS unsigned char* xcL = lds;
    LAS float* aL = (LAS float*)(lds + 69632); LAS float* bL = (LAS float*)(lds + 86016);
    LAS float* sA = (LAS float*)(lds + 102400); LAS float* sB = (LAS float*)(lds + 104448);
    LAS float* carry = (LAS float*)(lds + 106496);
    const int c16 = lane & 15, kq = lane >> 4, cg = tid & 15, rg = tid >> 4;
    for (int item = bx; item < 256; item += G) { const int b = item >> 6, blk = (item >> 3) & 7, oct = item & 7, ch0 = blk * 128 + oct * 16;
        float cw[4][8], cb[8];
#pragma unroll
        for (int q = 0; q < 8; ++q) { cb[q] = P.in[I_EV_CONV_B][e * 1024 + blk * 128 + cg * 8 + q];
#pragma unroll
            for (int i = 0; i < 4; ++i) cw[i][q] = P.in[I_EV_CONV_W][(size_t)(e * 4 + i) * 1024 + blk * 128 + cg * 8 + q]; }
        bf16x8v bfr[4], bfi[4];
        { const bf16* wg = (const bf16*)(P.ws + WS_WGATE) + ((size_t)(e * 8 + blk) * 256 + oct * 16 + c16) * 128 + 8 * kq;
#pragma unroll
          for (int s = 0; s < 4; ++s) { bfr[s] = *(const bf16x8v*)(wg + 32 * s); bfi[s] = *(const bf16x8v*)(wg + 128 * 128 + 32 * s); } }
        const float gab = P.in[I_EV_GA_B][e * 1024 + ch0 + c16], gxb = P.in[I_EV_GX_B][e * 1024 + ch0 + c16];
        const float sp8 = -8.0f * log1pf(expf(-P.in[I_EV_LAMBDA][e * 1024 + ch0 + c16]));
        if (tid < 16) carry[tid] = 0.f;
        for (int tc = 0; tc < 8; ++tc) { const int t0 = tc * 256;
            __syncthreads();
            {
                u32x4 xin[11];
#pragma unroll
                for (int i = 0; i < 11; ++i) { const int tt = t0 + 8 * rg - 3 + i;
                    xin[i] = (tt >= 0) ? *(const u32x4*)(XB + (size_t)(b * SEQ + tt) * 1024 + blk * 128 + cg * 8) : (u32x4){0u, 0u, 0u, 0u}; }
#pragma unroll
                for (int j = 0; j < 8; ++j) { float o[8];
#pragma unroll
                    for (int q = 0; q < 8; ++q) o[q] = cb[q];
#pragma unroll
                    for (int i = 0; i < 4; ++i) { const u32x4 x = xin[j + i];
                        o[0] += cw[i][0] * bf_lo(x.x); o[1] += cw[i][1] * bf_hi(x.x); o[2] += cw[i][2] * bf_lo(x.y); o[3] += cw[i][3] * bf_hi(x.y);
                        o[4] += cw[i][4] * bf_lo(x.z); o[5] += cw[i][5] * bf_hi(x.z); o[6] += cw[i][6] * bf_lo(x.w); o[7] += cw[i][7] * bf_hi(x.w); }
                    u32x4 w; w.x = cvt_pk_bf16(o[0], o[1]); w.y = cvt_pk_bf16(o[2], o[3]); w.z = cvt_pk_bf16(o[4], o[5]); w.w = cvt_pk_bf16(o[6], o[7]);
                    *(LAS u32x4*)(xcL + (8 * rg + j) * 272 + cg * 16) = w; }
            }
            __syncthreads();
#pragma unroll
            for (int rb = 0; rb < 2; ++rb) { const int row0 = 32 * wave + 16 * rb;
                f32x4 accr = {0.f, 0.f, 0.f, 0.f}, acci = {0.f, 0.f, 0.f, 0.f};
#pragma unroll
                for (int s = 0; s < 4; ++s) { const bf16x8v af = *(const LAS bf16x8v*)(xcL + (row0 + c16) * 272 + 64 * s + 16 * kq);
                    accr = __builtin_amdgcn_mfma_f32_16x16x32_bf16(af, bfr[s], accr, 0, 0, 0); acci = __builtin_amdgcn_mfma_f32_16x16x32_bf16(af, bfi[s], acci, 0, 0, 0); }
#pragma unroll
                for (int i = 0; i < 4; ++i) { const int row = row0 + 4 * kq + i;
                    const float rr = 1.0f / (1.0f + __expf(-(accr[i] + gab))), ig = 1.0f / (1.0f + __expf(-(acci[i] + gxb)));
                    const float a = __expf(sp8 * rr), mult = sqrtf(fmaxf(1.0f - a * a, 0.f));
                    const float xv = bf2f(*(const LAS unsigned short*)(xcL + row * 272 + (oct * 16 + c16) * 2));
                    aL[row * 16 + c16] = a; bL[row * 16 + c16] = mult * ig * xv; }
            }
            __syncthreads();
            float av[8], bv[8], A = 1.f, B = 0.f;
#pragma unroll
            for (int i = 0; i < 8; ++i) { av[i] = aL[(8 * rg + i) * 16 + cg]; bv[i] = bL[(8 * rg + i) * 16 + cg]; B = av[i] * B + bv[i]; A *= av[i]; }
            sA[rg * 16 + cg] = A; sB[rg * 16 + cg] = B;
            __syncthreads();
            float h = carry[cg];
            for (int j = 0; j < rg; ++j) h = sA[j * 16 + cg] * h + sB[j * 16 + cg];
#pragma unroll
            for (int i = 0; i < 8; ++i) { h = av[i] * h + bv[i]; const size_t row = (size_t)(b * SEQ + t0 + 8 * rg + i);
                MIX[row * 2048 + 1024 + ch0 + cg] = f2bf(h * bf2f(YB[row * 1024 + ch0 + cg])); }
            __syncthreads();
            if (rg == 31) carry[cg] = h;
        }
    }
}

constexpr int N_PHASES = 2 + 11 * NLAYER + 1;
#ifndef NREP_G
#define NREP_G 1
#endif
#ifndef NREP_M
#define NREP_M 1
#endif
#ifndef NREP_MB
#define NREP_MB 1
#endif
#ifndef NREP_E
#define NREP_E 1
#endif
#ifndef NREP_P
#define NREP_P 1
#endif
#ifndef MK_ONE_LAUNCH
#define MK_ONE_LAUNCH 1
#endif
__global__ void __launch_bounds__(512, 2) fwd(Params P) {
    extern __shared__ __attribute__((aligned(16))) unsigned char lds_raw[];
    LAS unsigned char* lds = (LAS unsigned char*)lds_raw;
    const int kwave = __builtin_amdgcn_readfirstlane((int)threadIdx.x >> 6);
    for (int u = threadIdx.x; u < (LDS_BYTES - LDSCTL_OFF) / 4; u += 512) ((LAS unsigned*)(lds + LDSCTL_OFF))[u] = 0u;
    __syncthreads();
    const KP kp = (KP)__builtin_amdgcn_kernarg_segment_ptr();
    const int ph_lo = kp->lo, ph_hi = kp->hi;
    unsigned* barw = (unsigned*)(kp->ws + WS_CTL) + CW_BAR + kp->li * XCD_BAR_WORDS;
    XcdBarrier bar; bar.bar = barw; bar.x = 0; bar.w0 = 0u; bar.st = nullptr;
    if (ph_hi - ph_lo > 1) bar = xcd_barrier_post(barw, (volatile LAS unsigned*)(lds + LDSCTL_OFF + 64));
    bar.w0 = (kwave == 0) ? 1u : 0u;
#define RUN(p) (ph_lo <= (p) && (p) < ph_hi)
#define SEAM(p) do { if (RUN(p) && RUN((p) + 1)) xcd_barrier(bar); } while (0)

    if (RUN(0)) for (int rep = 0; rep < NREP_P; ++rep) phase_ada(kp, kwave, lds);
    SEAM(0);
    if (RUN(1)) for (int rep = 0; rep < NREP_P; ++rep) phase_prep(kp, kwave, lds);
    SEAM(1);
    for (int l = 0; l < NLAYER; ++l) {
        const int pb = 2 + 11 * l, e = l >> 1; const bool odd = (l & 1) != 0;
        if (RUN(pb + 0) && l == 0) for (int rep = 0; rep < NREP_E; ++rep) phase_norm0(kp, kwave);
        if (l == 0) SEAM(pb + 0);
        if (RUN(pb + 1)) for (int rep = 0; rep < NREP_G; ++rep) { KPREF(P, kp); const int kwave_ = kwave; PHASE_IDS(); const bf16* H = (const bf16*)(P.ws + WS_H); bf16* Qb = (bf16*)(P.ws + WS_Q);
            if (!odd) { pg8::Gemm g{H, (const bf16*)(P.ws + WS_W_EVIN) + (size_t)e * EVEN_IN * DM, MT, EVEN_IN, DM}; pg8::StaticOrder S; S.init(MT, EVEN_IN, G, bx);
                pg8::EpiEvenIn E{Qb, (const float*)(P.ws + WS_COSA), (const float*)(P.ws + WS_SINA), QSCALE_A, (const float*)(P.ws + WS_SS) + (size_t)(2 * l) * MT * 32, (const float*)(P.ws + WS_CVEC) + CV_EVIN + (size_t)e * 4 * EVEN_IN, (LAS float*)(lds + RING_BYTES + 6144)};
                pg8::gemm_phase<pg8::EpiEvenIn, pg8::StaticOrder, true, true>(lds, g, S, E, tid); }
            else { pg8::Gemm g{H, (const bf16*)(P.ws + WS_W_ODIN) + (size_t)e * ODD_IN * DM, MT, ODD_IN, DM}; pg8::StaticOrder S; S.init(MT, ODD_IN, G, bx);
                pg8::EpiOddIn E{Qb, (bf16*)(P.ws + WS_K), (bf16*)(P.ws + WS_V), (bf16*)(P.ws + WS_XB), (const float*)(P.ws + WS_COSC), (const float*)(P.ws + WS_SINC), QSCALE_C, (const float*)(P.ws + WS_SS) + (size_t)(2 * l) * MT * 32, (const float*)(P.ws + WS_CVEC) + CV_ODIN + (size_t)e * 4 * ODD_IN, (LAS float*)(lds + RING_BYTES + 6144)};
                pg8::gemm_phase<pg8::EpiOddIn, pg8::StaticOrder, true, true>(lds, g, S, E, tid); }
        }
        SEAM(pb + 1);
        if (RUN(pb + 2)) for (int rep = 0; rep < NREP_M; ++rep) { if (!odd) phase_attn<0>(kp, kwave, lds, 0); else phase_attn<1>(kp, kwave, lds, e); }
        if (RUN(pb + 3)) for (int rep = 0; rep < NREP_MB; ++rep) { if (!odd) phase_lru(kp, kwave, lds, e); else phase_s5(kp, kwave, lds, e); }
        SEAM(pb + 3);
        if (RUN(pb + 4)) {
            if (odd) for (int rep = 0; rep < NREP_G; ++rep) { KPREF(P, kp); const int kwave_ = kwave; PHASE_IDS(); const bf16* YBb = (const bf16*)(P.ws + WS_YB); bf16* MIX = (bf16*)(P.ws + WS_MIX); pg8::Gemm g{YBb, (const bf16*)(P.ws + WS_W_GLU) + (size_t)e * 1024 * 1024, MT, 1024, 1024}; pg8::StaticOrder S; S.init(MT, 1024, G, bx);
                pg8::EpiGlu E{YBb, MIX, P.in[I_OD_GLU_B] + e * 1024};
                pg8::gemm_phase<pg8::EpiGlu, pg8::StaticOrder, true, true>(lds, g, S, E, tid); }
        }
        if (odd) SEAM(pb + 4);
        if (RUN(pb + 6)) for (int rep = 0; rep < NREP_G; ++rep) { KPREF(P, kp); const int kwave_ = kwave; PHASE_IDS(); const bf16* MIX = (const bf16*)(P.ws + WS_MIX); const float* mod = (const float*)(P.ws + WS_MOD);
            const bf16* W = odd ? (const bf16*)(P.ws + WS_W_ODOUT) + (size_t)e * DM * DM : (const bf16*)(P.ws + WS_W_EVOUT) + (size_t)e * DM * DM;
            pg8::Gemm g{MIX, W, MT, DM, DM}; pg8::StaticOrder S; S.init(MT, DM, G, bx);
            pg8::EpiResid E{l == 0 ? P.in[I_X] : P.out, rep + 1 < NREP_G ? (float*)(P.ws + WS_LB) : P.out, mod + (size_t)l * 4 * 12288 + 2 * DM, rep + 1 < NREP_G ? nullptr : (bf16*)(P.ws + WS_H), P.in[I_NORM_FFN] + l * DM, mod + (size_t)l * 4 * 12288 + 4 * DM, (float*)(P.ws + WS_SS) + (size_t)(2 * l + 1) * MT * 32};
            pg8::gemm_phase<pg8::EpiResid, pg8::StaticOrder, true, true>(lds, g, S, E, tid);
        }
        SEAM(pb + 6);
        if (RUN(pb + 8)) for (int rep = 0; rep < NREP_G; ++rep) { KPREF(P, kp); const int kwave_ = kwave; PHASE_IDS(); const bf16* H = (const bf16*)(P.ws + WS_H);
            pg8::Gemm g{H, (const bf16*)(P.ws + WS_W_FFIN) + (size_t)l * DFF2 * DM, MT, DFF2, DM}; pg8::StaticOrder S; S.init(MT, DFF2, G, bx);
            pg8::EpiFfnIn E{(bf16*)(P.ws + WS_ACT), (float*)(P.ws + WS_HALO_F), (float*)(P.ws + WS_HALO_L), P.in[I_FFN_CONV_W] + (size_t)l * 3 * DFF2, P.in[I_FFN_CONV_B] + (size_t)l * DFF2, (LAS float*)(lds + RING_BYTES), (const float*)(P.ws + WS_SS) + (size_t)(2 * l + 1) * MT * 32, (const float*)(P.ws + WS_CVEC) + CV_FFIN + (size_t)l * 4 * DFF2};
            pg8::gemm_phase<pg8::EpiFfnIn, pg8::StaticOrder, true, true>(lds, g, S, E, tid);
        }
        SEAM(pb + 8);
        if (RUN(pb + 10)) for (int rep = 0; rep < NREP_G; ++rep) { KPREF(P, kp); const int kwave_ = kwave; PHASE_IDS(); const bf16* ACT = (const bf16*)(P.ws + WS_ACT); const float* mod = (const float*)(P.ws + WS_MOD);
            pg8::Gemm g{ACT, (const bf16*)(P.ws + WS_W_FFOUT) + (size_t)l * DM * DFF, MT, DM, DFF}; pg8::StaticOrder S; S.init(MT, DM, G, bx);
            { pg8::Unit fu; int lastpm = -1; for (int i = 0; S.next(i, fu); ++i) if (fu.pm != lastpm) { lastpm = fu.pm;
                ffn_fix_panel((const float*)(P.ws + WS_HALO_F), (const float*)(P.ws + WS_HALO_L), (bf16*)(P.ws + WS_ACT), P.in[I_FFN_CONV_W] + (size_t)l * 3 * DFF2, P.in[I_FFN_CONV_B] + (size_t)l * DFF2, fu.pm, tid); }
              asm volatile("s_waitcnt vmcnt(0)" ::: "memory"); __syncthreads(); }
            pg8::EpiResid E{P.out, rep + 1 < NREP_G ? (float*)(P.ws + WS_LB) : P.out, mod + (size_t)l * 4 * 12288 + 5 * DM, (rep + 1 < NREP_G || l == NLAYER - 1) ? nullptr : (bf16*)(P.ws + WS_H), P.in[I_NORM_MIX] + (l + 1 < NLAYER ? l + 1 : l) * DM, mod + (size_t)(l + 1 < NLAYER ? l + 1 : l) * 4 * 12288 + DM, (float*)(P.ws + WS_SS) + (size_t)(2 * l + 2) * MT * 32};
            pg8::gemm_phase<pg8::EpiResid, pg8::StaticOrder, true, true>(lds, g, S, E, tid);
        }
        SEAM(pb + 10);
    }
    if (RUN(N_PHASES - 1)) phase_final(kp, kwave);
#undef RUN
#undef SEAM
}

extern "C" void kernel_launch(void* const* d_in, const int* in_sizes, int n_in, void* d_out, int out_size, void* d_ws, size_t ws_size, hipStream_t stream) {
    static int grid = 0;
    if (grid == 0) {
        if (n_in != N_INPUTS || out_size != MT * DM || ws_size < WS_END) { fprintf(stderr, "kernel_launch: unexpected shapes: n_in %d out %d ws %zu (need %zu)\n", n_in, out_size, ws_size, (size_t)WS_END); grid = -1; return; }
        int dev = 0, cus = 0, per_cu = 0;
        if (hipGetDevice(&dev) != hipSuccess || hipDeviceGetAttribute(&cus, hipDeviceAttributeMultiprocessorCount, dev) != hipSuccess) { grid = -1; return; }
        if (hipFuncSetAttribute((const void*)fwd, hipFuncAttributeMaxDynamicSharedMemorySize, LDS_BYTES) != hipSuccess) { fprintf(stderr, "kernel_launch: hipFuncSetAttribute failed\n"); grid = -1; return; }
        if (hipOccupancyMaxActiveBlocksPerMultiprocessor(&per_cu, (const void*)fwd, 512, LDS_BYTES) != hipSuccess || per_cu < 1) fprintf(stderr, "kernel_launch: occupancy query says %d\n", per_cu);
        (void)hipGetLastError();
        grid = cus;
    }
    if (grid < 0) return;
    if (hipMemsetAsync((char*)d_ws + WS_CTL, 0, CTL_ZERO_BYTES, stream) != hipSuccess) return;
    Params p{};
    for (int i = 0; i < N_INPUTS; ++i) p.in[i] = (const float*)d_in[i];
    p.out = (float*)d_out; p.ws = (unsigned char*)d_ws; p.pad = 0;
#if MK_ONE_LAUNCH
    p.lo = 0; p.hi = N_PHASES; p.li = 0;
    hipLaunchKernelGGL(fwd, dim3(grid), dim3(512), LDS_BYTES, stream, p);
#else
    for (int ph = 0; ph < N_PHASES; ++ph) { p.lo = ph; p.hi = ph + 1; p.li = 0; hipLaunchKernelGGL(fwd, dim3(grid), dim3(512), LDS_BYTES, stream, p); }
#endif
    const hipError_t le = hipPeekAtLastError();
    if (le != hipSuccess) fprintf(stderr, "kernel_launch: launch failed: %s\n", hipGetErrorName(le));
}
```

Measured before the change: 4.268 ms.

## Recast S5 scan as chunked MFMA matmuls and add strided far-window attention path

The S5 state-space mixer's sequential per-timestep complex recurrence is replaced by a chunked formulation. Per-group Toeplitz kernels and chunk-state transfer matrices are precomputed into workspace during the ada phase, so the intra-chunk output and chunk-end states become bf16 MFMA matmuls followed by a short 64-step scan. The S5 input is written in a group-major layout so it can be loaded contiguously. The dilated attention mode changes its query-to-wave mapping, limits the dense key range, and adds a separate loop over strided far keys. The changes add precomputed bf16 tables (with precision loss in the Toeplitz kernel), new workspace regions, and a repetition knob for barriers.

```diff
diff --git a/kernel.hip b/kernel.hip
--- a/kernel.hip
+++ b/kernel.hip
@@ -139,9 +139,9 @@
 #pragma unroll
             for (int ai = 0; ai < 2; ++ai)
 #pragma unroll
-                for (int m = 0; m < 4; ++m) { bf16_t* rowp = U + (size_t)(row0 + ai * HALF + m * 16) * 1024 + col0; const float rrm = rtab[wr * 64 + ai * HALF + m * 16 + fr];
-#pragma unroll
-                    for (int bj = 0; bj < 2; ++bj) *(u32x4*)(rowp + bj * HALF) = pack8(acc[ai][bj][m][0] * rrm + cv4[bj][0], acc[ai][bj][m][1] * rrm + cv4[bj][1]); }
+                for (int m = 0; m < 4; ++m) { bf16_t* rowp = U + ((size_t)(col0 >> 4) * 8192 + (size_t)(row0 + ai * HALF + m * 16)) * 16 + (col0 & 8); const float rrm = rtab[wr * 64 + ai * HALF + m * 16 + fr];
+#pragma unroll
+                    for (int bj = 0; bj < 2; ++bj) *(u32x4*)(rowp + (size_t)bj * 8 * 8192 * 16) = pack8(acc[ai][bj][m][0] * rrm + cv4[bj][0], acc[ai][bj][m][1] * rrm + cv4[bj][1]); }
         }
     }
 };
@@ -435,7 +435,7 @@
 struct Params { const float* in[N_INPUTS]; float* out; unsigned char* ws; int lo, hi, li, pad; };
 typedef const __attribute__((address_space(4))) Params* KP;
 #define KPREF(P, kp0) KP kp_ = (kp0); asm volatile("" : "+s"(kp_)); const __attribute__((address_space(4))) Params& P = *kp_
-#define PHASE_IDS() int tid = kwave_ * 64 + (int)__builtin_amdgcn_mbcnt_hi(~0u, __builtin_amdgcn_mbcnt_lo(~0u, 0u)); asm volatile("" : "+v"(tid)); const int lane = tid & 63, wave = __builtin_amdgcn_readfirstlane(tid >> 6); int bx = blockIdx.x; asm volatile("" : "+s"(bx)); const int G = gridDim.x; (void)lane; (void)wave; (void)G
+#define PHASE_IDS() int tid; asm volatile("v_mbcnt_lo_u32_b32 %0, -1, 0\n\tv_mbcnt_hi_u32_b32 %0, -1, %0" : "=v"(tid)); tid += kwave_ * 64;     const int lane = tid & 63, wave = __builtin_amdgcn_readfirstlane(tid >> 6); int bx = blockIdx.x; asm volatile("" : "+s"(bx)); const int G = gridDim.x; (void)lane; (void)wave; (void)G
 #define XB_TMO      128
 #define XB_XCNT(j)  (256  + 64 * (j))
 #define XB_XSUB(j)  (1280 + 64 * (j))
@@ -505,6 +505,61 @@
     }
     __syncthreads();
 }
+__device__ __forceinline__ void sincos_rev(double ang, float& s, float& c) {
+    double rev = ang * 0.15915494309189535; rev -= floor(rev); const float fr = (float)rev;
+    s = __builtin_amdgcn_sinf(fr); c = __builtin_amdgcn_cosf(fr);
+}
+
+constexpr size_t WS_S5TT = 604 * MiB, WS_S5T2 = 690 * MiB, WS_S5A32 = 707 * MiB;
+__device__ __forceinline__ void s5_pre(KP kp0, LAS unsigned char* lds, int og, int tid) { KPREF(P, kp0);
+    LAS float* apr = (LAS float*)lds; LAS float* api = apr + 33 * 64;
+    LAS float* bbr = api + 33 * 64; LAS float* bbi = bbr + 1024;
+    LAS float* cre = bbi + 1024; LAS float* cim = cre + 1024;
+    LAS float* kern = cim + 1024;
+    const int o = og >> 6, g = og & 63;
+    const float dt = expf(P.in[I_OD_LOG_DT][og]);
+    __syncthreads();
+    for (int idx = tid; idx < 33 * 64; idx += 512) { const int k = idx >> 6, p = idx & 63; const float are = P.in[I_OD_A_RE][og * 64 + p], aim = P.in[I_OD_A_IM][og * 64 + p];
+        const float er = expf((float)k * are * dt); float s, c; sincos_rev((double)k * (double)aim * (double)dt, s, c); apr[idx] = er * c; api[idx] = er * s; }
+    for (int idx = tid; idx < 1024; idx += 512) { cre[idx] = P.in[I_OD_C_RE][(size_t)og * 1024 + idx]; cim[idx] = P.in[I_OD_C_IM][(size_t)og * 1024 + idx]; }
+    __syncthreads();
+    for (int idx = tid; idx < 1024; idx += 512) { const int p = idx >> 4; const float are = P.in[I_OD_A_RE][og * 64 + p], aim = P.in[I_OD_A_IM][og * 64 + p];
+        const float xr = apr[64 + p] - 1.0f, xi = api[64 + p], den = 1.0f / (are * are + aim * aim), cr = (xr * are + xi * aim) * den, ci = (xi * are - xr * aim) * den;
+        const float br = P.in[I_OD_B_RE][(size_t)og * 1024 + idx], bi = P.in[I_OD_B_IM][(size_t)og * 1024 + idx];
+        bbr[idx] = cr * br - ci * bi; bbi[idx] = cr * bi + ci * br; }
+    if (tid < 64) ((f32x2*)(P.ws + WS_S5A32))[og * 64 + tid] = (f32x2){apr[32 * 64 + tid], api[32 * 64 + tid]};
+    __syncthreads();
+    {
+        const int pair = tid & 255, cp = pair >> 4, c = pair & 15, kh = tid >> 8; float acc[16];
+#pragma unroll
+        for (int kk = 0; kk < 16; ++kk) acc[kk] = 0.f;
+        for (int p = 0; p < 64; ++p) { const float gr = cre[cp * 64 + p] * bbr[p * 16 + c] - cim[cp * 64 + p] * bbi[p * 16 + c], gi = cre[cp * 64 + p] * bbi[p * 16 + c] + cim[cp * 64 + p] * bbr[p * 16 + c];
+#pragma unroll
+            for (int kk = 0; kk < 16; ++kk) acc[kk] += gr * apr[(16 * kh + kk) * 64 + p] - gi * api[(16 * kh + kk) * 64 + p]; }
+#pragma unroll
+        for (int kk = 0; kk < 16; ++kk) kern[(16 * kh + kk) * 256 + pair] = acc[kk];
+    }
+    __syncthreads();
+    bf16* TT = (bf16*)(P.ws + WS_S5TT) + (size_t)og * 512 * 640; bf16* T2 = (bf16*)(P.ws + WS_S5T2) + (size_t)og * 128 * 512;
+    for (int idx = tid; idx < 512 * 64; idx += 512) { const int n = idx >> 6, ic = idx & 63, i = ic >> 1, ch = ic & 1, j = n >> 4, cp = n & 15; float v[8];
+#pragma unroll
+        for (int cc = 0; cc < 8; ++cc) v[cc] = (j >= i) ? kern[(j - i) * 256 + cp * 16 + 8 * ch + cc] : 0.f;
+        u32x4 w; w.x = cvt_pk_bf16(v[0], v[1]); w.y = cvt_pk_bf16(v[2], v[3]); w.z = cvt_pk_bf16(v[4], v[5]); w.w = cvt_pk_bf16(v[6], v[7]);
+        *(u32x4*)(TT + (size_t)n * 640 + i * 16 + 8 * ch) = w; }
+    for (int idx = tid; idx < 512 * 16; idx += 512) { const int n = idx >> 4, q = idx & 15, j = n >> 4, cp = n & 15, im = q >> 3, p0 = (q & 7) * 8; float v[8];
+#pragma unroll
+        for (int cc = 0; cc < 8; ++cc) { const int p = p0 + cc; const float ar = apr[(j + 1) * 64 + p], ai = api[(j + 1) * 64 + p], cr = cre[cp * 64 + p], ci = cim[cp * 64 + p];
+            v[cc] = im ? -(cr * ai + ci * ar) : (cr * ar - ci * ai); }
+        u32x4 w; w.x = cvt_pk_bf16(v[0], v[1]); w.y = cvt_pk_bf16(v[2], v[3]); w.z = cvt_pk_bf16(v[4], v[5]); w.w = cvt_pk_bf16(v[6], v[7]);
+        *(u32x4*)(TT + (size_t)n * 640 + 512 + 64 * im + p0) = w; }
+    for (int idx = tid; idx < 128 * 64; idx += 512) { const int comp = idx >> 6, ic = idx & 63, i = ic >> 1, ch = ic & 1, p = comp & 63, im = comp >> 6; float v[8];
+        const float ar = apr[(31 - i) * 64 + p], ai = api[(31 - i) * 64 + p];
+#pragma unroll
+        for (int cc = 0; cc < 8; ++cc) { const float br = bbr[p * 16 + 8 * ch + cc], bi = bbi[p * 16 + 8 * ch + cc]; v[cc] = im ? (ar * bi + ai * br) : (ar * br - ai * bi); }
+        u32x4 w; w.x = cvt_pk_bf16(v[0], v[1]); w.y = cvt_pk_bf16(v[2], v[3]); w.z = cvt_pk_bf16(v[4], v[5]); w.w = cvt_pk_bf16(v[6], v[7]);
+        *(u32x4*)(T2 + (size_t)comp * 512 + i * 16 + 8 * ch) = w; }
+}
+
 
 __device__ __forceinline__ void phase_ada(KP kp0, int kwave_, LAS unsigned char* lds) { KPREF(P, kp0); PHASE_IDS();
     LAS float* cond = (LAS float*)lds;
@@ -534,6 +589,7 @@
         }
         __syncthreads();
     }
+    if (bx >= 192 || G < 256) for (int og = (G < 256 ? bx : bx - 192); og < 128; og += (G < 256 ? G : 64)) s5_pre(kp0, lds, og, tid);
 }
 
 __constant__ int TRJOBS[7][8] = {
@@ -565,10 +621,6 @@
         for (int k = 0; k < 64; ++k) { const float w = scr[k * 65 + lane]; a0 += sh[k0 + k] * w; a1 += sh[12288 + k0 + k] * w; a2 += sh[2 * 12288 + k0 + k] * w; a3 += sh[3 * 12288 + k0 + k] * w; }
         cv[dstr0 + lane] = a0; cv[N + dstr0 + lane] = a1; cv[2 * N + dstr0 + lane] = a2; cv[3 * N + dstr0 + lane] = a3; }
     LDS_WAIT(); asm volatile("" ::: "memory");
-}
-__device__ __forceinline__ void sincos_rev(double ang, float& s, float& c) {
-    double rev = ang * 0.15915494309189535; rev -= floor(rev); const float fr = (float)rev;
-    s = __builtin_amdgcn_sinf(fr); c = __builtin_amdgcn_cosf(fr);
 }
 __device__ __forceinline__ void phase_prep(KP kp0, int kwave_, LAS unsigned char* lds) { KPREF(P, kp0); PHASE_IDS();
     LAS float* scr = (LAS float*)(lds + wave * 16640);
@@ -783,10 +835,9 @@
     const int nunits = MODE == 0 ? 256 : 512;
     for (int unit = bx; unit < nunits; unit += G) {
         int b, head0, q0, kt0, kt1; size_t kvbase; int kvpitch; unsigned kx = 0u;
-        if (MODE == 0) { const int qb = 7 - (unit >> 5), bh = unit & 31; b = bh >> 3; head0 = bh & 7; q0 = qb * 256; kt0 = 0; kt1 = qb * 4 + 3; kvbase = (size_t)b * SEQ * 1024 + head0 * 128; kvpitch = 1024; }
+        if (MODE == 0) { const int qb = 7 - (unit >> 5), bh = unit & 31; b = bh >> 3; head0 = bh & 7; q0 = qb * 256; kt0 = qb >= 2 ? 4 * (qb - 2) : 0; kt1 = qb * 4 + 3; kvbase = (size_t)b * SEQ * 1024 + head0 * 128; kvpitch = 1024; }
         else { b = unit >> 7; const int kvh = (unit >> 6) & 1; kx = 128u * kvh; q0 = (unit & 63) * 32; head0 = 8 * kvh + wave; kt0 = (q0 >= 127 ? q0 - 127 : 0) >> 6; kt1 = (q0 + 31) >> 6; kvbase = (size_t)b * SEQ * 128; kvpitch = 128; }
-        const int qw0 = MODE == 0 ? q0 + 32 * wave : q0;
-        const int tq = qw0 + r;
+        const int tq = MODE == 0 ? q0 + 16 * (r & 15) + 2 * wave + (r >> 4) : q0 + r;
         const size_t qrow = (size_t)b * SEQ + tq;
         bf16x8v qf[NH][NKS];
 #pragma unroll
@@ -814,7 +865,7 @@
             LAS unsigned char* kb_ = lds + cur * ATT_BUF_BYTES; LAS unsigned char* vb_ = kb_ + ATT_TILE_BYTES;
             if (kt < kt1) { const size_t g0 = kvbase + (size_t)((kt + 1) * 64 + srow) * kvpitch + sch * 8, g1 = g0 + (size_t)32 * kvpitch;
                 kreg[0] = *(const u32x4*)(K + g0); kreg[1] = *(const u32x4*)(K + g1); vreg[0] = *(const u32x4*)(V + g0); vreg[1] = *(const u32x4*)(V + g1); }
-            if (64 * kt <= qw0 + 31) {
+            {
                 const int dq = tq - 64 * kt - 4 * hh;
 #pragma unroll
                 for (int hd = 0; hd < NH; ++hd) {
@@ -866,6 +917,47 @@
                 *(LAS u32x4*)(nb_ + ATT_TILE_BYTES + soff0) = vreg[0]; *(LAS u32x4*)(nb_ + ATT_TILE_BYTES + soff1) = vreg[1]; }
             __syncthreads();
         }
+        if (MODE == 0 && kt0 > 0) {
+            LAS unsigned char* pk = lds + wave * 16384; LAS unsigned char* pv = pk + 8192;
+            const int nfar = 4 * kt0;
+            for (int s = 0; s * 16 < nfar; ++s) {
+#pragma unroll
+                for (int jh = 0; jh < 2; ++jh) { u32x4 kf[4], vf[4];
+#pragma unroll
+                    for (int j = 0; j < 4; ++j) { const int row = (lane >> 4) + 4 * (4 * jh + j), keypos = 2 * wave + (row >> 4) + 16 * (16 * s + (row & 15)); const size_t g0 = kvbase + (size_t)keypos * kvpitch + (lane & 15) * 8;
+                        kf[j] = *(const u32x4*)(K + g0); vf[j] = *(const u32x4*)(V + g0); }
+#pragma unroll
+                    for (int j = 0; j < 4; ++j) { const unsigned so = offb((lane >> 4) + 4 * (4 * jh + j), lane & 15); *(LAS u32x4*)(pk + so) = kf[j]; *(LAS u32x4*)(pv + so) = vf[j]; } }
+                f32x16 S;
+#pragma unroll
+                for (int i = 0; i < 16; ++i) S[i] = 0.f;
+#pragma unroll
+                for (int s8 = 0; s8 < NKS; ++s8) { const bf16x8v kfr = *(const LAS bf16x8v*)(pk + kaddr[s8]); S = __builtin_amdgcn_mfma_f32_32x32x16_bf16(kfr, qf[0][s8], S, 0, 0, 0); }
+                float tmax = -INFINITY;
+#pragma unroll
+                for (int i = 0; i < 16; ++i) { const bool ok = (i >> 3) == (r >> 4); S[i] = ok ? S[i] : -INFINITY; tmax = fmaxf(tmax, S[i]); }
+                tmax = fmaxf(tmax, __shfl_xor(tmax, 32));
+                const float mn = fmaxf(m[0], tmax), corr = __builtin_amdgcn_exp2f(m[0] - mn); m[0] = mn;
+                float ps = 0.f;
+#pragma unroll
+                for (int i = 0; i < 16; ++i) { const float pvv = __builtin_amdgcn_exp2f(S[i] - mn); S[i] = pvv; ps += pvv; }
+                l[0] = l[0] * corr + ps;
+#pragma unroll
+                for (int c = 0; c < NDT; ++c)
+#pragma unroll
+                    for (int i = 0; i < 16; ++i) O[0][c][i] *= corr;
+#pragma unroll
+                for (int s2 = 0; s2 < 2; ++s2) {
+                    bf16x8v pf; { const unsigned a0 = cvt_pk_bf16(S[8 * s2 + 0], S[8 * s2 + 1]), a1 = cvt_pk_bf16(S[8 * s2 + 2], S[8 * s2 + 3]), a2 = cvt_pk_bf16(S[8 * s2 + 4], S[8 * s2 + 5]), a3 = cvt_pk_bf16(S[8 * s2 + 6], S[8 * s2 + 7]);
+                        pf = __builtin_bit_cast(bf16x8v, (u32x4){a0, a1, a2, a3}); }
+#pragma unroll
+                    for (int c = 0; c < NDT; ++c) {
+                        const s16x4 v0 = __builtin_amdgcn_ds_read_tr16_b64_v4i16((LAS s16x4*)(pv + vaddr[0][c] + 256 * (16 * s2)));
+                        const s16x4 v1 = __builtin_amdgcn_ds_read_tr16_b64_v4i16((LAS s16x4*)(pv + vaddr[1][c] + 256 * (16 * s2)));
+                        O[0][c] = __builtin_amdgcn_mfma_f32_32x32x16_bf16(cat8(v0, v1), pf, O[0][c], 0, 0, 0); }
+                }
+            }
+        }
 #pragma unroll
         for (int hd = 0; hd < NH; ++hd) {
             float lt = l[hd] + __shfl_xor(l[hd], 32);
@@ -879,63 +971,53 @@
                     *(u32x2*)(orow + 32 * c + 8 * g4 + 4 * hh) = o; }
         }
     }
-}
-
+    __syncthreads();
+}
 __device__ __forceinline__ void phase_s5(KP kp0, int kwave_, LAS unsigned char* lds, int o_idx) { KPREF(P, kp0); PHASE_IDS();
-    const bf16* U = (const bf16*)(P.ws + WS_XB); bf16* Z = (bf16*)(P.ws + WS_YB);
-    LAS unsigned char* uL = lds;
-    LAS unsigned char* hL = lds + 65536 + wave * 8704;
-    LAS float* eL = (LAS float*)(lds + 65536 + 8 * 8704);
+    const bf16* Ug = (const bf16*)(P.ws + WS_XB); bf16* Z = (bf16*)(P.ws + WS_YB);
+    constexpr int UP = 1296;
+    LAS unsigned char* uc = lds; LAS float* eL = (LAS float*)(lds + 64 * UP);
     const int r = lane & 31, hh = lane >> 5;
-    for (int bg = bx; bg < 256; bg += G) { const int b = bg >> 6, g = bg & 63;
+    for (int bg = bx; bg < 256; bg += G) { const int b = bg >> 6, g = bg & 63, og = o_idx * 64 + g;
+        const bf16* TT = (const bf16*)(P.ws + WS_S5TT) + (size_t)og * 512 * 640; const bf16* T2 = (const bf16*)(P.ws + WS_S5T2) + (size_t)og * 128 * 512;
         __syncthreads();
-#pragma unroll
-        for (int j = 0; j < 8; ++j) { const int n = tid + 512 * j, row = n >> 1, hf = n & 1;
-            *(LAS u32x4*)(uL + row * 32 + hf * 16) = *(const u32x4*)(U + (size_t)(b * SEQ + row) * 1024 + g * 16 + hf * 8); }
-        const f32x2 ab = ((const f32x2*)(P.ws + WS_S5T + (size_t)o_idx * MiB))[g * 64 + lane];
-        const f32x2* bbp = (const f32x2*)(P.ws + WS_S5T + (size_t)o_idx * MiB + 65536) + (size_t)(g * 64 + lane) * 16;
-        f32x2 bb[16];
-#pragma unroll
-        for (int c = 0; c < 16; ++c) bb[c] = bbp[c];
+        { const int row = tid >> 3, piece = tid & 7; const bf16* src = Ug + ((size_t)g * MT + (size_t)b * SEQ + 32 * row) * 16 + piece * 64;
+#pragma unroll
+          for (int q = 0; q < 8; ++q) *(LAS u32x4*)(uc + row * UP + (piece * 8 + q) * 16) = *(const u32x4*)(src + q * 8); }
         __syncthreads();
-        const int t0 = wave * 256;
-        float hr = 0.f, hi = 0.f;
-#define S5_STEP(t) { const u32x4 u0 = *(const LAS u32x4*)(uL + (t) * 32), u1 = *(const LAS u32x4*)(uL + (t) * 32 + 16); \
-            const float uf[16] = {bf_lo(u0.x), bf_hi(u0.x), bf_lo(u0.y), bf_hi(u0.y), bf_lo(u0.z), bf_hi(u0.z), bf_lo(u0.w), bf_hi(u0.w), bf_lo(u1.x), bf_hi(u1.x), bf_lo(u1.y), bf_hi(u1.y), bf_lo(u1.z), bf_hi(u1.z), bf_lo(u1.w), bf_hi(u1.w)}; \
-            float bur = 0.f, bui = 0.f; _Pragma("unroll") for (int c = 0; c < 16; ++c) { bur += uf[c] * bb[c][0]; bui += uf[c] * bb[c][1]; } \
-            const float nr = ab[0] * hr - ab[1] * hi + bur, ni = ab[0] * hi + ab[1] * hr + bui; hr = nr; hi = ni; }
-        for (int t = t0; t < t0 + 256; ++t) S5_STEP(t)
-        eL[(wave * 64 + lane) * 2] = hr; eL[(wave * 64 + lane) * 2 + 1] = hi;
-        float pr = ab[0], pi = ab[1];
-#pragma unroll
-        for (int q = 0; q < 8; ++q) { const float nr = pr * pr - pi * pi, ni = 2.f * pr * pi; pr = nr; pi = ni; }
+        {
+            const int rt = wave & 1, ct = wave >> 1; f32x16 acc;
+#pragma unroll
+            for (int i = 0; i < 16; ++i) acc[i] = 0.f;
+            const bf16* bp = T2 + (size_t)(32 * ct + r) * 512 + 8 * hh;
+#pragma unroll 8
+            for (int s = 0; s < 32; ++s) { const bf16x8v bf = *(const bf16x8v*)(bp + 16 * s); const bf16x8v af = *(const LAS bf16x8v*)(uc + (32 * rt + r) * UP + 32 * s + 16 * hh);
+                acc = __builtin_amdgcn_mfma_f32_32x32x16_bf16(af, bf, acc, 0, 0, 0); }
+#pragma unroll
+            for (int i = 0; i < 16; ++i) eL[(32 * rt + (i & 3) + 8 * (i >> 2) + 4 * hh) * 128 + 32 * ct + r] = acc[i];
+        }
         __syncthreads();
-        hr = 0.f; hi = 0.f;
-        for (int w = 0; w < wave; ++w) { const float er = eL[(w * 64 + lane) * 2], ei = eL[(w * 64 + lane) * 2 + 1]; const float nr = pr * hr - pi * hi + er, ni = pr * hi + pi * hr + ei; hr = nr; hi = ni; }
-        bf16x8v cf[8];
-#pragma unroll
-        for (int s = 0; s < 8; ++s) { u32x4 w4 = {0u, 0u, 0u, 0u};
-            if (r < 16) { const float* cp = P.in[s < 4 ? I_OD_C_RE : I_OD_C_IM] + ((size_t)(o_idx * 64 + g) * 16 + r) * 64 + 16 * (s & 3) + 8 * hh; const float sg = s < 4 ? 1.f : -1.f;
-                const f32x4 c0 = *(const f32x4*)cp, c1 = *(const f32x4*)(cp + 4);
-                w4.x = cvt_pk_bf16(sg * c0[0], sg * c0[1]); w4.y = cvt_pk_bf16(sg * c0[2], sg * c0[3]); w4.z = cvt_pk_bf16(sg * c1[0], sg * c1[1]); w4.w = cvt_pk_bf16(sg * c1[2], sg * c1[3]); }
-            cf[s] = __builtin_bit_cast(bf16x8v, w4); }
-        const float dsk = r < 16 ? P.in[I_OD_D][o_idx * 1024 + g * 16 + r] : 0.f;
-        for (int tb = 0; tb < 8; ++tb) {
-            for (int tt = 0; tt < 32; ++tt) { const int t = t0 + tb * 32 + tt; S5_STEP(t)
-                *(LAS unsigned short*)(hL + tt * 272 + lane * 2) = f2bf(hr); *(LAS unsigned short*)(hL + tt * 272 + 128 + lane * 2) = f2bf(hi); }
-            f32x16 Y;
-#pragma unroll
-            for (int i = 0; i < 16; ++i) Y[i] = 0.f;
-#pragma unroll
-            for (int s = 0; s < 8; ++s) { const bf16x8v af = *(const LAS bf16x8v*)(hL + r * 272 + 32 * s + 16 * hh); Y = __builtin_amdgcn_mfma_f32_32x32x16_bf16(af, cf[s], Y, 0, 0, 0); }
-            if (r < 16) {
-#pragma unroll
-                for (int i = 0; i < 16; ++i) { const int t = t0 + tb * 32 + (i & 3) + 8 * (i >> 2) + 4 * hh;
-                    const float uv = bf2f(*(const LAS unsigned short*)(uL + t * 32 + r * 2));
-                    Z[(size_t)(b * SEQ + t) * 1024 + g * 16 + r] = f2bf(gelu_tanh(Y[i] + dsk * uv)); }
-            }
-        }
-#undef S5_STEP
+        if (wave == 0) { const f32x2 a32 = ((const f32x2*)(P.ws + WS_S5A32))[og * 64 + lane]; float hr = 0.f, hi = 0.f;
+            for (int ch = 0; ch < 64; ++ch) { *(LAS unsigned short*)(uc + ch * UP + 1024 + lane * 2) = f2bf(hr); *(LAS unsigned short*)(uc + ch * UP + 1152 + lane * 2) = f2bf(hi);
+                const float er = eL[ch * 128 + lane], ei = eL[ch * 128 + 64 + lane]; const float nr = a32[0] * hr - a32[1] * hi + er, ni = a32[0] * hi + a32[1] * hr + ei; hr = nr; hi = ni; } }
+        __syncthreads();
+        const float dsk = P.in[I_OD_D][o_idx * 1024 + g * 16 + (r & 15)];
+#pragma unroll
+        for (int cti = 0; cti < 2; ++cti) { const int ct = wave + 8 * cti; f32x16 acc0, acc1;
+#pragma unroll
+            for (int i = 0; i < 16; ++i) { acc0[i] = 0.f; acc1[i] = 0.f; }
+            const bf16* bp = TT + (size_t)(32 * ct + r) * 640 + 8 * hh;
+#pragma unroll 8
+            for (int s = 0; s < 40; ++s) { const bf16x8v bf = *(const bf16x8v*)(bp + 16 * s);
+                const bf16x8v a0 = *(const LAS bf16x8v*)(uc + r * UP + 32 * s + 16 * hh), a1 = *(const LAS bf16x8v*)(uc + (32 + r) * UP + 32 * s + 16 * hh);
+                acc0 = __builtin_amdgcn_mfma_f32_32x32x16_bf16(a0, bf, acc0, 0, 0, 0); acc1 = __builtin_amdgcn_mfma_f32_32x32x16_bf16(a1, bf, acc1, 0, 0, 0); }
+            const int n = 32 * ct + r, j = n >> 4, cp = n & 15;
+#pragma unroll
+            for (int rt = 0; rt < 2; ++rt)
+#pragma unroll
+                for (int i = 0; i < 16; ++i) { const int ch = 32 * rt + (i & 3) + 8 * (i >> 2) + 4 * hh; const float y = (rt ? acc1[i] : acc0[i]) + dsk * bf2f(*(const LAS unsigned short*)(uc + ch * UP + n * 2));
+                    Z[((size_t)b * SEQ + 32 * ch + j) * 1024 + g * 16 + cp] = f2bf(gelu_tanh(y)); }
+        }
     }
 }
 
@@ -1017,6 +1099,9 @@
 #endif
 #ifndef NREP_MB
 #define NREP_MB 1
+#endif
+#ifndef NREP_BAR
+#define NREP_BAR 1
 #endif
 #ifndef NREP_E
 #define NREP_E 1
@@ -1040,7 +1125,7 @@
     if (ph_hi - ph_lo > 1) bar = xcd_barrier_post(barw, (volatile LAS unsigned*)(lds + LDSCTL_OFF + 64));
     bar.w0 = (kwave == 0) ? 1u : 0u;
 #define RUN(p) (ph_lo <= (p) && (p) < ph_hi)
-#define SEAM(p) do { if (RUN(p) && RUN((p) + 1)) xcd_barrier(bar); } while (0)
+#define SEAM(p) do { if (RUN(p) && RUN((p) + 1)) for (int rb_ = 0; rb_ < NREP_BAR; ++rb_) xcd_barrier(bar); } while (0)
 
     if (RUN(0)) for (int rep = 0; rep < NREP_P; ++rep) phase_ada(kp, kwave, lds);
     SEAM(0);
@@ -1060,7 +1145,7 @@
         }
         SEAM(pb + 1);
         if (RUN(pb + 2)) for (int rep = 0; rep < NREP_M; ++rep) { if (!odd) phase_attn<0>(kp, kwave, lds, 0); else phase_attn<1>(kp, kwave, lds, e); }
-        if (RUN(pb + 3)) for (int rep = 0; rep < NREP_MB; ++rep) { if (!odd) phase_lru(kp, kwave, lds, e); else phase_s5(kp, kwave, lds, e); }
+        if (RUN(pb + 3)) for (int rep = 0; rep < (odd ? NREP_MB : 1); ++rep) { if (!odd) phase_lru(kp, kwave, lds, e); else phase_s5(kp, kwave, lds, e); }
         SEAM(pb + 3);
         if (RUN(pb + 4)) {
             if (odd) for (int rep = 0; rep < NREP_G; ++rep) { KPREF(P, kp); const int kwave_ = kwave; PHASE_IDS(); const bf16* YBb = (const bf16*)(P.ws + WS_YB); bf16* MIX = (bf16*)(P.ws + WS_MIX); pg8::Gemm g{YBb, (const bf16*)(P.ws + WS_W_GLU) + (size_t)e * 1024 * 1024, MT, 1024, 1024}; pg8::StaticOrder S; S.init(MT, 1024, G, bx);
@@ -1071,7 +1156,7 @@
         if (RUN(pb + 6)) for (int rep = 0; rep < NREP_G; ++rep) { KPREF(P, kp); const int kwave_ = kwave; PHASE_IDS(); const bf16* MIX = (const bf16*)(P.ws + WS_MIX); const float* mod = (const float*)(P.ws + WS_MOD);
             const bf16* W = odd ? (const bf16*)(P.ws + WS_W_ODOUT) + (size_t)e * DM * DM : (const bf16*)(P.ws + WS_W_EVOUT) + (size_t)e * DM * DM;
             pg8::Gemm g{MIX, W, MT, DM, DM}; pg8::StaticOrder S; S.init(MT, DM, G, bx);
-            pg8::EpiResid E{l == 0 ? P.in[I_X] : P.out, rep + 1 < NREP_G ? (float*)(P.ws + WS_LB) : P.out, mod + (size_t)l * 4 * 12288 + 2 * DM, rep + 1 < NREP_G ? nullptr : (bf16*)(P.ws + WS_H), P.in[I_NORM_FFN] + l * DM, mod + (size_t)l * 4 * 12288 + 4 * DM, (float*)(P.ws + WS_SS) + (size_t)(2 * l + 1) * MT * 32};
+            pg8::EpiResid E{l == 0 ? P.in[I_X] : P.out, rep + 1 < NREP_G ? (float*)(P.ws + 710 * MiB) : P.out, mod + (size_t)l * 4 * 12288 + 2 * DM, rep + 1 < NREP_G ? nullptr : (bf16*)(P.ws + WS_H), P.in[I_NORM_FFN] + l * DM, mod + (size_t)l * 4 * 12288 + 4 * DM, (float*)(P.ws + WS_SS) + (size_t)(2 * l + 1) * MT * 32};
             pg8::gemm_phase<pg8::EpiResid, pg8::StaticOrder, true, true>(lds, g, S, E, tid);
         }
         SEAM(pb + 6);
@@ -1086,7 +1171,7 @@
             { pg8::Unit fu; int lastpm = -1; for (int i = 0; S.next(i, fu); ++i) if (fu.pm != lastpm) { lastpm = fu.pm;
                 ffn_fix_panel((const float*)(P.ws + WS_HALO_F), (const float*)(P.ws + WS_HALO_L), (bf16*)(P.ws + WS_ACT), P.in[I_FFN_CONV_W] + (size_t)l * 3 * DFF2, P.in[I_FFN_CONV_B] + (size_t)l * DFF2, fu.pm, tid); }
               asm volatile("s_waitcnt vmcnt(0)" ::: "memory"); __syncthreads(); }
-            pg8::EpiResid E{P.out, rep + 1 < NREP_G ? (float*)(P.ws + WS_LB) : P.out, mod + (size_t)l * 4 * 12288 + 5 * DM, (rep + 1 < NREP_G || l == NLAYER - 1) ? nullptr : (bf16*)(P.ws + WS_H), P.in[I_NORM_MIX] + (l + 1 < NLAYER ? l + 1 : l) * DM, mod + (size_t)(l + 1 < NLAYER ? l + 1 : l) * 4 * 12288 + DM, (float*)(P.ws + WS_SS) + (size_t)(2 * l + 2) * MT * 32};
+            pg8::EpiResid E{P.out, rep + 1 < NREP_G ? (float*)(P.ws + 710 * MiB) : P.out, mod + (size_t)l * 4 * 12288 + 5 * DM, (rep + 1 < NREP_G || l == NLAYER - 1) ? nullptr : (bf16*)(P.ws + WS_H), P.in[I_NORM_MIX] + (l + 1 < NLAYER ? l + 1 : l) * DM, mod + (size_t)(l + 1 < NLAYER ? l + 1 : l) * 4 * 12288 + DM, (float*)(P.ws + WS_SS) + (size_t)(2 * l + 2) * MT * 32};
             pg8::gemm_phase<pg8::EpiResid, pg8::StaticOrder, true, true>(lds, g, S, E, tid);
         }
         SEAM(pb + 10);
```

Result: faster. 4.011 ms (-6.0%).
